# Performance work log

Measured on AMD Instinct MI355X. Metric: run time of the kernel, lower is better.

Reference implementation:

```python
"""Hybrid autoregressive decoder trunk: DEPTH layers, each
  x -> x + 1/2 * postnorm(SwiGLU(prenorm(x)))      macaron half-step FFN 1
    -> x + postnorm(HybridMixer(prenorm(x)))       parallel head groups (Hymba style)
    -> x + 1/2 * postnorm(SwiGLU(prenorm(x)))      macaron half-step FFN 2
HybridMixer: one combined input projection whose columns are partitioned among
  A) S5 complex-diagonal state-space groups (32 groups x 16 channels, 64 complex states per group,
     ZOH discretisation, associative scan over positions), Re(C s) + D u, then GELU + sigmoid GLU,
  B) gated DeltaNet heads (6 x 128) with short causal depthwise conv on q/k/v, per-head decay,
     chunked WY form, gated RMSNorm output,
  C) causal dilated sliding-window attention heads (6 x 128); every head evaluates the branches
     (window, dilation) = (128,1), (512,4), (2048,16) on keys gathered by stride; branch outputs are
     merged per position by their softmax denominators; a T5 relative-position bias table shared by
     all layers is added to the logits,
then per-group output normalisation, concatenation over head groups, one output projection.
Inputs: x (BATCH, SEQ, D_MODEL) float32 plus layer-stacked parameters (leading DEPTH axis) and
the shared relative-bias table (N_BUCKETS, ATTN_HEADS).
Output: (BATCH, SEQ, D_MODEL).
"""
import math
import jax
import jax.numpy as jnp
from jax import lax

D_MODEL = 2048
BATCH = 2
SEQ = 4096
DEPTH = 4

SSM_GROUPS = 32
SSM_CH = 16
SSM_STATE = 64
SSM_WIDTH = SSM_GROUPS * SSM_CH
SSM_DT_MIN = 1e-3
SSM_DT_MAX = 1e-1
DN_HEADS = 6
DN_HEAD_DIM = 128
DN_WIDTH = DN_HEADS * DN_HEAD_DIM
DN_CONV = 4
DN_CHUNK = 64
ATTN_HEADS = 6
ATTN_HEAD_DIM = 128
ATTN_WIDTH = ATTN_HEADS * ATTN_HEAD_DIM
DILATED_PAIRS = ((128, 1), (512, 4), (2048, 16))
ATTN_BLOCK = 128
N_BUCKETS = 32
REL_MAX_DIST = 2048
D_MIX = SSM_WIDTH + DN_WIDTH + ATTN_WIDTH
IN_SPLITS = (SSM_WIDTH, ATTN_WIDTH, ATTN_WIDTH, ATTN_WIDTH, 3 * DN_WIDTH, DN_WIDTH, DN_HEADS, DN_HEADS)
N_IN_COLS = SSM_WIDTH + 3 * ATTN_WIDTH + 4 * DN_WIDTH + 2 * DN_HEADS
D_FF = 5632
NORM_EPS = 1e-6
NEG_INF = -1e30


def rms_norm(x, gain):
    xf = x.astype(jnp.float32)
    y = xf * lax.rsqrt(jnp.mean(xf * xf, axis=-1, keepdims=True) + NORM_EPS)
    return (y * gain.astype(jnp.float32)).astype(x.dtype)


def l2_normalize(x):
    return x * lax.rsqrt(jnp.sum(x * x, axis=-1, keepdims=True) + NORM_EPS)


def swiglu(h, w_gate, w_up, w_down):
    return (jax.nn.silu(h @ w_gate) * (h @ w_up)) @ w_down


def causal_depthwise_conv(x, w):
    k_width, channels = w.shape
    return lax.conv_general_dilated(x, w[:, None, :], window_strides=(1,), padding=((k_width - 1, 0),),
                                    dimension_numbers=('NWC', 'WIO', 'NWC'), feature_group_count=channels)


def s5_layer(u, lam_re, lam_im, b_re, b_im, c_re, c_im, d_skip, log_dt, glu_w, glu_b):
    bsz, seq, _ = u.shape
    f32 = jnp.float32
    uf = u.astype(f32).reshape(bsz, seq, SSM_GROUPS, SSM_CH)
    lam = lax.complex(lam_re.astype(f32), lam_im.astype(f32))
    dt = jnp.exp(log_dt.astype(f32))[:, None]
    lam_bar = jnp.exp(lam * dt)
    b = lax.complex(b_re.astype(f32), b_im.astype(f32))
    b_bar = ((lam_bar - 1.0) / lam)[..., None] * b
    c = lax.complex(c_re.astype(f32), c_im.astype(f32))
    bu = jnp.einsum('gpc,bsgc->bsgp', b_bar, uf.astype(jnp.complex64))
    a = jnp.broadcast_to(lam_bar, bu.shape)

    def combine(e1, e2):
        a1, b1 = e1
        a2, b2 = e2
        return a1 * a2, a2 * b1 + b2

    _, states = lax.associative_scan(combine, (a, bu), axis=1)
    y = jnp.einsum('gcp,bsgp->bsgc', c, states).real + d_skip.astype(f32).reshape(SSM_GROUPS, SSM_CH) * uf
    y = jax.nn.gelu(y.reshape(bsz, seq, SSM_WIDTH))
    return y * jax.nn.sigmoid(y @ glu_w.astype(f32) + glu_b.astype(f32))


def to_chunks(t, chunk):
    bsz, seq, heads = t.shape[:3]
    t = t.reshape(bsz, seq // chunk, chunk, heads, *t.shape[3:])
    return jnp.moveaxis(t, 3, 1)


def gated_delta_rule(q, k, v, g, beta):
    bsz, seq, heads, dk = q.shape
    dv = v.shape[-1]
    q = to_chunks(q * dk ** -0.5, DN_CHUNK)
    k, v = to_chunks(k, DN_CHUNK), to_chunks(v, DN_CHUNK)
    g, beta = to_chunks(g, DN_CHUNK), to_chunks(beta, DN_CHUNK)
    gc = jnp.cumsum(g, axis=-1)
    idx = jnp.arange(DN_CHUNK)
    causal = idx[:, None] >= idx[None, :]
    strict = idx[:, None] > idx[None, :]
    decay = jnp.exp(jnp.where(causal, gc[..., :, None] - gc[..., None, :], NEG_INF))
    k_beta = k * beta[..., None]
    a_mat = jnp.where(strict, jnp.einsum('bhnck,bhnek->bhnce', k_beta, k) * decay, 0.0)
    eye = jnp.eye(DN_CHUNK, dtype=jnp.float32)
    t_inv = lax.linalg.triangular_solve(eye + a_mat, jnp.broadcast_to(eye, a_mat.shape),
                                        left_side=True, lower=True, unit_diagonal=True)
    u = jnp.einsum('bhnce,bhnev->bhncv', t_inv, v * beta[..., None])
    w = jnp.einsum('bhnce,bhnek->bhnck', t_inv, k_beta * jnp.exp(gc)[..., None])
    attn = jnp.einsum('bhnck,bhnek->bhnce', q, k) * decay
    q_dec = q * jnp.exp(gc)[..., None]
    k_tail = k * jnp.exp(gc[..., -1:] - gc)[..., None]
    chunk_decay = jnp.exp(gc[..., -1])
    xs = tuple(jnp.moveaxis(t, 2, 0) for t in (q_dec, k_tail, u, w, attn, chunk_decay))

    def step(state, inp):
        qd, kt, un, wn, an, dec = inp
        v_new = un - jnp.einsum('bhck,bhkv->bhcv', wn, state)
        o = jnp.einsum('bhck,bhkv->bhcv', qd, state) + jnp.einsum('bhce,bhev->bhcv', an, v_new)
        state = state * dec[..., None, None] + jnp.einsum('bhck,bhcv->bhkv', kt, v_new)
        return state, o

    state0 = jnp.zeros((bsz, heads, dk, dv), jnp.float32)
    _, o = lax.scan(step, state0, xs)
    o = jnp.moveaxis(o, 0, 2).reshape(bsz, heads, seq, dv)
    return jnp.swapaxes(o, 1, 2)


def t5_bucket(dist):
    max_exact = N_BUCKETS // 2
    d = jnp.maximum(dist, 1).astype(jnp.float32)
    large = max_exact + jnp.log(d / max_exact) / math.log(REL_MAX_DIST / max_exact) * (N_BUCKETS - max_exact)
    large = jnp.minimum(large.astype(jnp.int32), N_BUCKETS - 1)
    return jnp.where(dist < max_exact, dist, large)


def dilated_branch(q, k, v, rel_bias, window, dil):
    bsz, seq, heads, dh = q.shape
    blk = ATTN_BLOCK
    sub_len = seq // dil
    n_blocks = -(-sub_len // blk)
    sub_pad = n_blocks * blk

    def to_sub(t):
        t = t.astype(jnp.float32).reshape(bsz, sub_len, dil, heads, dh).transpose(0, 2, 1, 3, 4)
        return jnp.pad(t, ((0, 0), (0, 0), (0, sub_pad - sub_len), (0, 0), (0, 0)))

    def band(t):
        tp = jnp.pad(t, ((0, 0), (0, 0), (blk, 0), (0, 0), (0, 0)))
        prev = tp[:, :, :sub_pad].reshape(bsz, dil, n_blocks, blk, heads, dh)
        cur = tp[:, :, blk:].reshape(bsz, dil, n_blocks, blk, heads, dh)
        return jnp.concatenate([prev, cur], axis=3)

    qb = to_sub(q).reshape(bsz, dil, n_blocks, blk, heads, dh) * dh ** -0.5
    kb = band(to_sub(k))
    vb = band(to_sub(v))
    rel = blk + jnp.arange(blk)[:, None] - jnp.arange(2 * blk)[None, :]
    key_idx = jnp.arange(n_blocks)[:, None] * blk + jnp.arange(2 * blk)[None, :] - blk
    valid = ((rel >= 0) & (rel <= window // dil))[None] & (key_idx >= 0)[:, None, :]
    bias = jnp.moveaxis(rel_bias.astype(jnp.float32)[t5_bucket(jnp.maximum(rel, 0) * dil)], -1, 0)
    logits = jnp.einsum('bgnqhd,bgnkhd->bhgnqk', qb, kb) + bias[None, :, None, None]
    logits = jnp.where(valid[None, None, None], logits, NEG_INF)
    m = jnp.max(logits, axis=-1, keepdims=True)
    p = jnp.exp(logits - m)
    s = jnp.sum(p, axis=-1, keepdims=True)
    o = jnp.einsum('bhgnqk,bgnkhd->bgnqhd', p / s, vb)
    lse = (m + jnp.log(s))[..., 0].reshape(bsz, heads, dil, sub_pad)[..., :sub_len]
    o = o.reshape(bsz, dil, sub_pad, heads, dh)[:, :, :sub_len].transpose(0, 2, 1, 3, 4).reshape(bsz, seq, heads, dh)
    lse = lse.transpose(0, 3, 2, 1).reshape(bsz, seq, heads)
    return o, lse


def dilated_attention(q, k, v, rel_bias):
    outs, lses = [], []
    for window, dil in DILATED_PAIRS:
        o, lse = dilated_branch(q, k, v, rel_bias, window, dil)
        outs.append(o)
        lses.append(lse)
    weights = jax.nn.softmax(jnp.stack(lses, axis=0), axis=0)
    return jnp.einsum('gbsh,gbshd->bshd', weights, jnp.stack(outs, axis=0))


def hybrid_mixer(h, w_in, w_out, ssm_lambda_re, ssm_lambda_im, ssm_b_re, ssm_b_im, ssm_c_re, ssm_c_im,
                 ssm_d, ssm_log_dt, ssm_glu_w, ssm_glu_b, ssm_out_gain, dn_conv_w, dn_a_log, dn_dt_bias,
                 dn_norm_gain, attn_out_gain, rel_bias):
    bsz, seq, _ = h.shape
    f32 = jnp.float32
    proj = h @ w_in
    cuts = [sum(IN_SPLITS[:i + 1]) for i in range(len(IN_SPLITS) - 1)]
    u_ssm, a_q, a_k, a_v, dn_qkv, dn_z, dn_a, dn_b = jnp.split(proj, cuts, axis=-1)

    y_ssm = rms_norm(s5_layer(u_ssm, ssm_lambda_re, ssm_lambda_im, ssm_b_re, ssm_b_im, ssm_c_re, ssm_c_im,
                              ssm_d, ssm_log_dt, ssm_glu_w, ssm_glu_b), ssm_out_gain)

    qkv = jax.nn.silu(causal_depthwise_conv(dn_qkv, dn_conv_w)).astype(f32)
    d_q, d_k, d_v = [t.reshape(bsz, seq, DN_HEADS, DN_HEAD_DIM) for t in jnp.split(qkv, 3, axis=-1)]
    d_q, d_k = l2_normalize(d_q), l2_normalize(d_k)
    beta = jax.nn.sigmoid(dn_b.astype(f32))
    g = -jnp.exp(dn_a_log.astype(f32)) * jax.nn.softplus(dn_a.astype(f32) + dn_dt_bias.astype(f32))
    o_dn = gated_delta_rule(d_q, d_k, d_v, g, beta)
    o_dn = rms_norm(o_dn, dn_norm_gain) * jax.nn.silu(dn_z.astype(f32).reshape(bsz, seq, DN_HEADS, DN_HEAD_DIM))
    y_dn = o_dn.reshape(bsz, seq, DN_WIDTH)

    at_q, at_k, at_v = [t.reshape(bsz, seq, ATTN_HEADS, ATTN_HEAD_DIM) for t in (a_q, a_k, a_v)]
    o_at = dilated_attention(at_q, at_k, at_v, rel_bias).reshape(bsz, seq, ATTN_WIDTH)
    y_at = rms_norm(o_at, attn_out_gain)

    mix = jnp.concatenate([y_ssm.astype(h.dtype), y_dn.astype(h.dtype), y_at.astype(h.dtype)], axis=-1)
    return mix @ w_out


def setup_inputs(seed: int = 0) -> dict:
    key = jax.random.key(seed)
    ks = jax.random.split(key, 24)
    f32 = jnp.float32

    def nrm(k, shape, scale):
        return scale * jax.random.normal(k, shape, f32)

    x = jax.random.normal(ks[0], (BATCH, SEQ, D_MODEL), f32)
    norm_gains = 1.0 + nrm(ks[1], (DEPTH, 6, D_MODEL), 0.05)
    ffn_w_gate = nrm(ks[2], (DEPTH, 2, D_MODEL, D_FF), D_MODEL ** -0.5)
    ffn_w_up = nrm(ks[3], (DEPTH, 2, D_MODEL, D_FF), D_MODEL ** -0.5)
    ffn_w_down = nrm(ks[4], (DEPTH, 2, D_FF, D_MODEL), D_FF ** -0.5)
    w_in = nrm(ks[5], (DEPTH, D_MODEL, N_IN_COLS), D_MODEL ** -0.5)
    w_out = nrm(ks[6], (DEPTH, D_MIX, D_MODEL), D_MIX ** -0.5)
    n_idx = jnp.arange(SSM_STATE, dtype=f32)
    ssm_lambda_re = -0.5 + nrm(ks[7], (DEPTH, SSM_GROUPS, SSM_STATE), 0.01)
    ssm_lambda_im = math.pi * n_idx + nrm(ks[8], (DEPTH, SSM_GROUPS, SSM_STATE), 0.01)
    ssm_b_re = nrm(ks[9], (DEPTH, SSM_GROUPS, SSM_STATE, SSM_CH), (2 * SSM_CH) ** -0.5)
    ssm_b_im = nrm(ks[10], (DEPTH, SSM_GROUPS, SSM_STATE, SSM_CH), (2 * SSM_CH) ** -0.5)
    ssm_c_re = nrm(ks[11], (DEPTH, SSM_GROUPS, SSM_CH, SSM_STATE), (2 * SSM_STATE) ** -0.5)
    ssm_c_im = nrm(ks[12], (DEPTH, SSM_GROUPS, SSM_CH, SSM_STATE), (2 * SSM_STATE) ** -0.5)
    ssm_d = nrm(ks[13], (DEPTH, SSM_WIDTH), 1.0)
    ssm_log_dt = jax.random.uniform(ks[14], (DEPTH, SSM_GROUPS), f32, math.log(SSM_DT_MIN), math.log(SSM_DT_MAX))
    ssm_glu_w = nrm(ks[15], (DEPTH, SSM_WIDTH, SSM_WIDTH), SSM_WIDTH ** -0.5)
    ssm_glu_b = nrm(ks[16], (DEPTH, SSM_WIDTH), 0.02)
    ssm_out_gain = 1.0 + nrm(ks[17], (DEPTH, SSM_WIDTH), 0.05)
    dn_conv_w = nrm(ks[18], (DEPTH, DN_CONV, 3 * DN_WIDTH), DN_CONV ** -0.5)
    dn_a_log = jnp.log(jax.random.uniform(ks[19], (DEPTH, DN_HEADS), f32, 1.0, 16.0))
    dt = jnp.exp(jax.random.uniform(ks[20], (DEPTH, DN_HEADS), f32, math.log(1e-3), math.log(1e-1)))
    dn_dt_bias = dt + jnp.log(-jnp.expm1(-dt))
    dn_norm_gain = 1.0 + nrm(ks[21], (DEPTH, DN_HEAD_DIM), 0.05)
    attn_out_gain = 1.0 + nrm(ks[22], (DEPTH, ATTN_WIDTH), 0.05)
    rel_bias = nrm(ks[23], (N_BUCKETS, ATTN_HEADS), 0.5)
    return {'x': x, 'norm_gains': norm_gains, 'ffn_w_gate': ffn_w_gate, 'ffn_w_up': ffn_w_up,
            'ffn_w_down': ffn_w_down, 'w_in': w_in, 'w_out': w_out,
            'ssm_lambda_re': ssm_lambda_re, 'ssm_lambda_im': ssm_lambda_im,
            'ssm_b_re': ssm_b_re, 'ssm_b_im': ssm_b_im, 'ssm_c_re': ssm_c_re, 'ssm_c_im': ssm_c_im,
            'ssm_d': ssm_d, 'ssm_log_dt': ssm_log_dt, 'ssm_glu_w': ssm_glu_w, 'ssm_glu_b': ssm_glu_b,
            'ssm_out_gain': ssm_out_gain, 'dn_conv_w': dn_conv_w, 'dn_a_log': dn_a_log,
            'dn_dt_bias': dn_dt_bias, 'dn_norm_gain': dn_norm_gain, 'attn_out_gain': attn_out_gain,
            'rel_bias': rel_bias}


def reference(x, norm_gains, ffn_w_gate, ffn_w_up, ffn_w_down, w_in, w_out,
              ssm_lambda_re, ssm_lambda_im, ssm_b_re, ssm_b_im, ssm_c_re, ssm_c_im,
              ssm_d, ssm_log_dt, ssm_glu_w, ssm_glu_b, ssm_out_gain, dn_conv_w, dn_a_log,
              dn_dt_bias, dn_norm_gain, attn_out_gain, rel_bias):
    for l in range(DEPTH):
        gains = norm_gains[l]
        h = rms_norm(x, gains[0])
        x = x + 0.5 * rms_norm(swiglu(h, ffn_w_gate[l, 0], ffn_w_up[l, 0], ffn_w_down[l, 0]), gains[1])
        h = rms_norm(x, gains[2])
        mix = hybrid_mixer(h, w_in[l], w_out[l], ssm_lambda_re[l], ssm_lambda_im[l], ssm_b_re[l], ssm_b_im[l],
                           ssm_c_re[l], ssm_c_im[l], ssm_d[l], ssm_log_dt[l], ssm_glu_w[l], ssm_glu_b[l],
                           ssm_out_gain[l], dn_conv_w[l], dn_a_log[l], dn_dt_bias[l], dn_norm_gain[l],
                           attn_out_gain[l], rel_bias)
        x = x + rms_norm(mix, gains[3])
        h = rms_norm(x, gains[4])
        x = x + 0.5 * rms_norm(swiglu(h, ffn_w_gate[l, 1], ffn_w_up[l, 1], ffn_w_down[l, 1]), gains[5])
    return x
```

## Files before the change

### kernel.hip

```cpp
#include <hip/hip_runtime.h>
#include <cstdio>
#include <cstdint>
namespace pg8 {
#define PG8_LAS __attribute__((address_space(3)))
typedef unsigned short bf16_t;
typedef short bf16x8 __attribute__((ext_vector_type(8)));
typedef float f32x4 __attribute__((ext_vector_type(4)));
typedef unsigned u32x4 __attribute__((ext_vector_type(4)));
constexpr int BM = 256, BK = 64, HALF = 128, HTB = HALF * BK * 2  , STAGE_BYTES = 8 * HTB, NXCD = 8, WGM = 8;

__host__ __device__ __forceinline__ int lds_byte(int r, int c) { const int st = (r >> 4) * 2 + (c >> 5), rr = r & 15, cc = c & 31, ob = rr * 64 + cc * 2; return st * 1024 + (ob ^ (((ob >> 9) & 1) << 5)); }
__host__ __device__ __forceinline__ void stage_rc(int b, int& R, int& C) { const int st = b / 1024, sb = b % 1024, swz = sb ^ (((sb >> 9) & 1) << 5); R = (st >> 1) * 16 + swz / 64; C = (st & 1) * 32 + (swz % 64) / 2; }
__host__ __device__ __forceinline__ int perm32(int rho) { const int n = rho >> 4, i = rho & 15; return 8 * (i >> 2) + 4 * n + (i & 3); }

struct Unit { int pm, pn; };
struct Gemm { const bf16_t* A; const bf16_t* Bt; int M, N, K; };

struct StaticOrder {
    int nM, nN, nwg, G, c;
    __host__ __device__ void init(int M, int N, int G_, int c_) { nM = M / BM; nN = N / BM; nwg = nM * nN; G = G_; c = c_; }
    __host__ __device__ bool next(int i, Unit& u) const {
        const long L = (long)i * G + c; if (L >= nwg) return false;
        int wgid = (int)L; { const int q = nwg / NXCD, r = nwg % NXCD, xcd = wgid % NXCD, off = wgid / NXCD; wgid = (xcd < r ? xcd * (q + 1) : r * (q + 1) + (xcd - r) * q) + off; }
        const int nig = WGM * nN, gid = wgid / nig, fm = gid * WGM, gsz = (nM - fm) < WGM ? (nM - fm) : WGM;
        u.pm = fm + ((wgid % nig) % gsz); u.pn = (wgid % nig) / gsz; return true;
    }
    __device__ __forceinline__ void a_ready(const Unit&) const {}
    __device__ __forceinline__ void done(const Unit&) const {}
};

typedef float f32x2c __attribute__((ext_vector_type(2))); typedef __bf16 bf16x2c __attribute__((ext_vector_type(2)));
__device__ __forceinline__ unsigned cvt_pk_bf16(float lo, float hi) { const f32x2c v = {lo, hi}; return __builtin_bit_cast(unsigned, __builtin_convertvector(v, bf16x2c)); }
struct EpiF32 {
    static constexpr bool PERM = false, AFTER_DRAIN = false;
    float* C; int ldc;
    __device__ __forceinline__ void operator()(const f32x4 (&acc)[2][2][4][2], const Unit& u, int wr, int wc, int fr, int fq) const {
        const int row0 = u.pm * BM + wr * 64 + fr, col0 = u.pn * BM + wc * 32 + 4 * fq;
#pragma unroll
        for (int ai = 0; ai < 2; ++ai)
#pragma unroll
            for (int m = 0; m < 4; ++m) { float* rowp = C + (size_t)(row0 + ai * HALF + m * 16) * ldc + col0;
#pragma unroll
                for (int bj = 0; bj < 2; ++bj)
#pragma unroll
                    for (int n = 0; n < 2; ++n) *(f32x4*)(rowp + bj * HALF + n * 16) = acc[ai][bj][m][n]; }
    }
};
struct EpiBf16P {
    static constexpr bool PERM = true, AFTER_DRAIN = false;
    bf16_t* O; int ldc;
    __device__ __forceinline__ void operator()(const f32x4 (&acc)[2][2][4][2], const Unit& u, int wr, int wc, int fr, int fq) const {
        const int row0 = u.pm * BM + wr * 64 + fr, col0 = u.pn * BM + wc * 32 + 8 * fq;
#pragma unroll
        for (int ai = 0; ai < 2; ++ai)
#pragma unroll
            for (int m = 0; m < 4; ++m) { bf16_t* rowp = O + (size_t)(row0 + ai * HALF + m * 16) * ldc + col0;
#pragma unroll
                for (int bj = 0; bj < 2; ++bj) { const f32x4 v0 = acc[ai][bj][m][0], v1 = acc[ai][bj][m][1];
                    u32x4 w; w.x = cvt_pk_bf16(v0[0], v0[1]); w.y = cvt_pk_bf16(v0[2], v0[3]); w.z = cvt_pk_bf16(v1[0], v1[1]); w.w = cvt_pk_bf16(v1[2], v1[3]);
                    *(u32x4*)(rowp + bj * HALF) = w; } }
    }
};
struct EpiSwiGLU {
    static constexpr bool PERM = true, AFTER_DRAIN = false;
    bf16_t* O; int ldc;
    __device__ __forceinline__ static float silu_mul(float g, float u) { return g * u * __builtin_amdgcn_rcpf(1.0f + __builtin_amdgcn_exp2f(-1.44269504089f * g)); }
    __device__ __forceinline__ void operator()(const f32x4 (&acc)[2][2][4][2], const Unit& u, int wr, int wc, int fr, int fq) const {
        const int row0 = u.pm * BM + wr * 64 + fr, col0 = u.pn * HALF + wc * 32 + 8 * fq;
#pragma unroll
        for (int ai = 0; ai < 2; ++ai)
#pragma unroll
            for (int m = 0; m < 4; ++m) { bf16_t* rowp = O + (size_t)(row0 + ai * HALF + m * 16) * ldc + col0;
                const f32x4 g0 = acc[ai][0][m][0], g1 = acc[ai][0][m][1], u0 = acc[ai][1][m][0], u1 = acc[ai][1][m][1];
                u32x4 w; w.x = cvt_pk_bf16(silu_mul(g0[0], u0[0]), silu_mul(g0[1], u0[1])); w.y = cvt_pk_bf16(silu_mul(g0[2], u0[2]), silu_mul(g0[3], u0[3]));
                w.z = cvt_pk_bf16(silu_mul(g1[0], u1[0]), silu_mul(g1[1], u1[1])); w.w = cvt_pk_bf16(silu_mul(g1[2], u1[2]), silu_mul(g1[3], u1[3]));
                *(u32x4*)rowp = w; }
    }
};

template <class Epi, class Sched, bool ALIGN_EPI = false, bool SP2 = false>
__device__ __forceinline__ void gemm_phase(PG8_LAS unsigned char* lds, const Gemm g, const Sched& S, const Epi& E, int tid_in) {
    const int tid = tid_in, wid = __builtin_amdgcn_readfirstlane(tid >> 6), lane = tid & 63, wr = wid >> 2, wc = wid & 3, fr = lane & 15, fq = lane >> 4;
    const int K = g.K, nt = K / BK;
    unsigned voffA[2], voffB[2];
#pragma unroll
    for (int i = 0; i < 2; ++i) { int R, C; stage_rc(tid * 16 + i * 8192, R, C); const int Rb = Epi::PERM ? ((R & ~31) + perm32(R & 31)) : R;
        voffA[i] = (unsigned)(R * K + C) * 2u; voffB[i] = (unsigned)(Rb * K + C) * 2u; }
    const size_t kstep = (size_t)(BK * 2);
    const size_t hstep = (size_t)HALF * K * 2;
    const size_t tstep = 2 * hstep;
    const unsigned ldsw = (unsigned)wid * 1024u;
    const int aoff = lds_byte(wr * 64 + fr, fq * 8), boff = lds_byte(wc * 32 + fr, fq * 8);
#define PG8_SA(b, h) (((b) * 2 + (h)) * HTB)
#define PG8_SB(b, h) ((4 + (b) * 2 + (h)) * HTB)
#define PG8_STAGE(bufoff, gbase, voff) do { _Pragma("unroll") for (int _i = 0; _i < 2; ++_i) \
        __builtin_amdgcn_global_load_lds((const unsigned*)((const char*)(gbase) + (voff)[_i]), (PG8_LAS unsigned*)(lds + (bufoff) + ldsw + _i * 8192), 16, 0, 0); } while (0)
#define PG8_LDA(dst, b, h) do { _Pragma("unroll") for (int m = 0; m < 4; ++m) _Pragma("unroll") for (int k = 0; k < 2; ++k) dst[m][k] = *(const PG8_LAS bf16x8*)(lds + PG8_SA(b, h) + aoff + m * 2048 + k * 1024); } while (0)
#define PG8_LDB(dst, b, h) do { _Pragma("unroll") for (int n = 0; n < 2; ++n) _Pragma("unroll") for (int k = 0; k < 2; ++k) dst[n][k] = *(const PG8_LAS bf16x8*)(lds + PG8_SB(b, h) + boff + n * 2048 + k * 1024); } while (0)
#define PG8_MMA(ai, bj, At, Bt) do { __builtin_amdgcn_s_setprio(1); _Pragma("unroll") for (int m = 0; m < 4; ++m) _Pragma("unroll") for (int n = 0; n < 2; ++n) _Pragma("unroll") for (int k = 0; k < 2; ++k) \
        acc[ai][bj][m][n] = __builtin_amdgcn_mfma_f32_16x16x32_bf16(Bt[n][k], At[m][k], acc[ai][bj][m][n], 0, 0, 0); __builtin_amdgcn_s_setprio(0); } while (0)
#define PG8_WAIT_V(n) asm volatile("s_waitcnt vmcnt(" #n ")" ::: "memory")
#define PG8_WAIT_L(n) asm volatile("s_waitcnt lgkmcnt(" #n ")" ::: "memory")
#define PG8_BAR __builtin_amdgcn_s_barrier()
#define PG8_SCHED __builtin_amdgcn_sched_barrier(0)
    Unit cur, nxt; int ui = 0;
    if (!S.next(0, cur)) return;
    f32x4 acc[2][2][4][2];
#pragma unroll
    for (int a = 0; a < 2; ++a)
#pragma unroll
        for (int b = 0; b < 2; ++b)
#pragma unroll
            for (int m = 0; m < 4; ++m)
#pragma unroll
                for (int n = 0; n < 2; ++n) acc[a][b][m][n] = (f32x4){0.f, 0.f, 0.f, 0.f};
    bf16x8 At[4][2], B0[2][2], B1[2][2];
    const char* cA = (const char*)g.A + (size_t)cur.pm * tstep; const char* cB = (const char*)g.Bt + (size_t)cur.pn * tstep;
    S.a_ready(cur);
    if constexpr (SP2) {
        PG8_STAGE(PG8_SB(0, 0), cB, voffB); PG8_STAGE(PG8_SB(0, 1), cB + hstep, voffB); PG8_STAGE(PG8_SA(0, 0), cA, voffA); PG8_STAGE(PG8_SA(0, 1), cA + hstep, voffA);
        if (wr == 1) PG8_BAR;
        PG8_WAIT_V(2); PG8_BAR;
        PG8_STAGE(PG8_SB(1, 0), cB + kstep, voffB); PG8_STAGE(PG8_SA(1, 0), cA + kstep, voffA); PG8_STAGE(PG8_SB(1, 1), cB + hstep + kstep, voffB);
        PG8_WAIT_V(6); PG8_BAR;
    } else {
        PG8_STAGE(PG8_SB(0, 0), cB, voffB); PG8_STAGE(PG8_SA(0, 0), cA, voffA); PG8_STAGE(PG8_SB(0, 1), cB + hstep, voffB); PG8_STAGE(PG8_SA(0, 1), cA + hstep, voffA);
        if (wr == 1) PG8_BAR;
        PG8_WAIT_V(4); PG8_BAR;
        PG8_STAGE(PG8_SB(1, 0), cB + kstep, voffB); PG8_STAGE(PG8_SA(1, 0), cA + kstep, voffA); PG8_STAGE(PG8_SB(1, 1), cB + hstep + kstep, voffB);
        PG8_WAIT_V(6); PG8_BAR;
    }
    for (;;) {
        const bool has_next = S.next(ui + 1, nxt);
        const char* nA = has_next ? (const char*)g.A + (size_t)nxt.pm * tstep : cA; const char* nB = has_next ? (const char*)g.Bt + (size_t)nxt.pn * tstep : cB;
        for (int t = 0; t < nt; t += 2) {
            const bool last = (t == nt - 2);
            const char* a1 = cA + (size_t)(t + 1) * kstep;
            const char* a2 = last ? nA : cA + (size_t)(t + 2) * kstep; const char* b2 = last ? nB : cB + (size_t)(t + 2) * kstep;
            const char* a3 = a2 + kstep; const char* b3 = b2 + kstep;
            if (last && has_next) S.a_ready(nxt);
            if constexpr (SP2) {
            PG8_LDB(B0, 0, 0); PG8_LDB(B1, 0, 1); PG8_SCHED; PG8_LDA(At, 0, 0); PG8_STAGE(PG8_SA(1, 1), a1 + hstep, voffA);
            PG8_WAIT_V(8); PG8_WAIT_L(0); PG8_BAR; PG8_MMA(0, 0, At, B0); PG8_MMA(0, 1, At, B1); PG8_BAR; PG8_SCHED;
            PG8_LDA(At, 0, 1); PG8_STAGE(PG8_SB(0, 0), b2, voffB); PG8_STAGE(PG8_SB(0, 1), b2 + hstep, voffB); PG8_STAGE(PG8_SA(0, 0), a2, voffA);
            PG8_WAIT_V(8); PG8_WAIT_L(0); PG8_BAR; PG8_MMA(1, 0, At, B0); PG8_MMA(1, 1, At, B1); PG8_BAR; PG8_SCHED;
            PG8_LDB(B0, 1, 0); PG8_LDB(B1, 1, 1); PG8_SCHED; PG8_LDA(At, 1, 0); PG8_STAGE(PG8_SA(0, 1), a2 + hstep, voffA);
            PG8_WAIT_V(8); PG8_WAIT_L(0); PG8_BAR; PG8_MMA(0, 0, At, B0); PG8_MMA(0, 1, At, B1); PG8_BAR; PG8_SCHED;
            PG8_LDA(At, 1, 1); PG8_STAGE(PG8_SB(1, 0), b3, voffB); PG8_STAGE(PG8_SB(1, 1), b3 + hstep, voffB); PG8_STAGE(PG8_SA(1, 0), a3, voffA);
            PG8_WAIT_V(8); PG8_WAIT_L(0); PG8_BAR; PG8_MMA(1, 0, At, B0); PG8_MMA(1, 1, At, B1); PG8_BAR; PG8_SCHED;
            } else {
            PG8_LDB(B0, 0, 0); PG8_SCHED; PG8_LDA(At, 0, 0); PG8_STAGE(PG8_SA(1, 1), a1 + hstep, voffA);
            PG8_WAIT_L(8); PG8_BAR; PG8_WAIT_L(0); PG8_MMA(0, 0, At, B0); PG8_BAR; PG8_SCHED;
            PG8_LDB(B1, 0, 1); PG8_STAGE(PG8_SB(0, 0), b2, voffB);
            PG8_BAR; PG8_WAIT_L(0); PG8_MMA(0, 1, At, B1); PG8_BAR;
            PG8_LDA(At, 0, 1); PG8_STAGE(PG8_SA(0, 0), a2, voffA);
            PG8_BAR; PG8_WAIT_L(0); PG8_MMA(1, 0, At, B0); PG8_BAR; PG8_SCHED;
            PG8_STAGE(PG8_SB(0, 1), b2 + hstep, voffB);
            PG8_WAIT_V(6); PG8_BAR; PG8_MMA(1, 1, At, B1); PG8_BAR;
            PG8_LDB(B0, 1, 0); PG8_SCHED; PG8_LDA(At, 1, 0); PG8_STAGE(PG8_SA(0, 1), a2 + hstep, voffA);
            PG8_WAIT_L(8); PG8_BAR; PG8_WAIT_L(0); PG8_MMA(0, 0, At, B0); PG8_BAR; PG8_SCHED;
            PG8_LDB(B1, 1, 1); PG8_STAGE(PG8_SB(1, 0), b3, voffB);
            PG8_BAR; PG8_WAIT_L(0); PG8_MMA(0, 1, At, B1); PG8_BAR;
            PG8_LDA(At, 1, 1); PG8_STAGE(PG8_SA(1, 0), a3, voffA);
            PG8_BAR; PG8_WAIT_L(0); PG8_MMA(1, 0, At, B0); PG8_BAR; PG8_SCHED;
            PG8_STAGE(PG8_SB(1, 1), b3 + hstep, voffB);
            PG8_WAIT_V(6); PG8_BAR; PG8_MMA(1, 1, At, B1); PG8_BAR;
            }
        }
        if constexpr (ALIGN_EPI) { if (wr == 0) PG8_BAR; }
        if constexpr (!Epi::AFTER_DRAIN) { E(acc, cur, wr, wc, fr, fq); S.done(cur); }
        if (!has_next) break;
#pragma unroll
        for (int a = 0; a < 2; ++a)
#pragma unroll
            for (int b = 0; b < 2; ++b)
#pragma unroll
                for (int m = 0; m < 4; ++m)
#pragma unroll
                    for (int n = 0; n < 2; ++n) acc[a][b][m][n] = (f32x4){0.f, 0.f, 0.f, 0.f};
        cur = nxt; cA = nA; cB = nB; ++ui;
        if constexpr (ALIGN_EPI) { if (wr == 1) PG8_BAR; }
    }
    PG8_WAIT_V(0);
    if constexpr (!ALIGN_EPI) { if (wr == 0) PG8_BAR; }
    PG8_BAR;
    if constexpr (Epi::AFTER_DRAIN) { E.fused(acc, cur, wr, wc, fr, fq, lds, wid, lane); S.done(cur); }
#undef PG8_SA
#undef PG8_SB
#undef PG8_STAGE
#undef PG8_LDA
#undef PG8_LDB
#undef PG8_MMA
#undef PG8_WAIT_V
#undef PG8_WAIT_L
#undef PG8_BAR
#undef PG8_SCHED
}
}

#define LAS __attribute__((address_space(3)))
typedef unsigned short bf16_t;
typedef float f32x4 __attribute__((ext_vector_type(4)));
typedef float f32x2 __attribute__((ext_vector_type(2)));
typedef unsigned u32x4 __attribute__((ext_vector_type(4)));
typedef unsigned u32x2 __attribute__((ext_vector_type(2)));
constexpr int NWAVES = 8, NTHR = 512;
constexpr int D = 2048, SEQ = 4096, M = 8192, DEPTH = 4, DFF = 5632, NGU = 2 * DFF, NIN = 5900, NINP = 6144;
constexpr int PC_SSM = 0, PC_AQ = 512, PC_AK = 1280, PC_AV = 2048, PC_DQKV = 2816, PC_DZ = 5120, PC_DA = 5888, PC_DB = 5894;
constexpr float EPS = 1e-6f;
enum { I_X = 0, I_GAINS, I_WG, I_WU, I_WD, I_WIN, I_WOUT, I_LRE, I_LIM, I_BRE, I_BIM, I_CRE, I_CIM, I_SD, I_LOGDT, I_GLUW, I_GLUB, I_SGAIN, I_CONVW, I_ALOG, I_DTB, I_DNG, I_ATG, I_RELB, N_IN };
constexpr size_t MiB = 1ull << 20;
constexpr size_t WS_CTL = 0, CTL_ZERO_BYTES = 1 * MiB;
constexpr size_t WS_WGU = 1 * MiB;
constexpr size_t WS_WD = WS_WGU + 352 * MiB;
constexpr size_t WS_WIN = WS_WD + 176 * MiB;
constexpr size_t WS_WOUT = WS_WIN + 96 * MiB;
constexpr size_t WS_WGLU = WS_WOUT + 32 * MiB;
constexpr size_t WS_X = WS_WGLU + 2 * MiB;
constexpr size_t WS_H = WS_X + 64 * MiB;
constexpr size_t WS_ACT = WS_H + 32 * MiB;
constexpr size_t WS_Y = WS_ACT + 88 * MiB;
constexpr size_t WS_PROJ = WS_Y + 64 * MiB;
constexpr size_t WS_MIX = WS_PROJ + 192 * MiB;
constexpr size_t WS_SSME = WS_MIX + 32 * MiB;
constexpr size_t WS_YG = WS_SSME + 2 * MiB;
constexpr size_t WS_YGB = WS_YG + 16 * MiB;
constexpr size_t WS_Z = WS_YGB + 8 * MiB;
constexpr size_t WS_DQ = WS_Z + 16 * MiB;
constexpr size_t WS_DK = WS_DQ + 24 * MiB;
constexpr size_t WS_DV = WS_DK + 24 * MiB;
constexpr size_t WS_DO = WS_DV + 24 * MiB;
constexpr size_t WS_DBG = WS_DO + 24 * MiB;
constexpr size_t WS_DWN = WS_DQ;
constexpr size_t WS_DQD = WS_DWN + 12 * MiB;
constexpr size_t WS_DKT = WS_DQD + 12 * MiB;
constexpr size_t WS_DAT = WS_DKT + 12 * MiB;
constexpr size_t WS_DUD = WS_DAT + 6 * MiB;
constexpr size_t WS_DCD = WS_DUD + 24 * MiB;
static_assert(WS_DCD + 1 * MiB <= WS_DO, "DN overlay");
constexpr size_t WS_AO = WS_DBG + 1 * MiB;
constexpr size_t WS_ALSE = WS_AO + 72 * MiB;
constexpr size_t WS_DSS = WS_ALSE + 1 * MiB;
constexpr size_t WS_DVN = WS_DSS + 24 * MiB;
constexpr size_t WS_END = WS_DVN + 12 * MiB;
constexpr int CW_BAR = 4096;
constexpr int LDS_BYTES = 155648, MISC_OFF = LDS_BYTES - 256;

#define XB_TMO      128
#define XB_XCNT(j)  (256  + 64 * (j))
#define XB_XSUB(j)  (1280 + 64 * (j))
#define XB_XGEN(j)  (2304 + 64 * (j))
#define XB_TOP      3328
#define XB_TOPGEN   3392
#define XCD_BAR_WORDS 3456
#define XB_SPIN_CAP (1u << 18)

__device__ __forceinline__ unsigned xb_ld(unsigned* p)              { return __hip_atomic_load(p, __ATOMIC_RELAXED, __HIP_MEMORY_SCOPE_AGENT); }
__device__ __forceinline__ unsigned xb_add(unsigned* p, unsigned v) { return __hip_atomic_fetch_add(p, v, __ATOMIC_RELAXED, __HIP_MEMORY_SCOPE_AGENT); }
__device__ __forceinline__ unsigned xb_xcc_id() { return (unsigned)__builtin_amdgcn_s_getreg((3 << 11) | 20) & 0xFu; }
#define XB_SPIN(cond, bar) do { unsigned _sp = 0; while (cond) { __builtin_amdgcn_s_sleep(1); \
    if ((++_sp & 255u) == 0u) { if (xb_ld(&(bar)[XB_TMO])) break; if (_sp > XB_SPIN_CAP) { atomicAdd(&(bar)[XB_TMO], 1u); break; } } } } while (0)

struct XcdBarrier {
    unsigned* bar; unsigned x;
    volatile LAS unsigned* st;
};

__device__ __forceinline__ XcdBarrier xcd_barrier_post(unsigned* bar, volatile LAS unsigned* st) {
    XcdBarrier b; b.bar = bar; b.x = xb_xcc_id(); b.st = st;
    if (threadIdx.x == 0) (void)xb_add(&bar[XB_XCNT(b.x)], 1u);
    return b;
}
__device__ __forceinline__ void xcd_barrier_complete(unsigned* bar, unsigned x, unsigned& nloc, unsigned& nx) {
    const unsigned G = gridDim.x * gridDim.y * gridDim.z;
    unsigned sum, cnt, mine, sp = 0u;
    for (;;) {
        sum = 0u; cnt = 0u; mine = 0u;
#pragma unroll
        for (unsigned j = 0; j < 16; ++j) { const unsigned c = xb_ld(&bar[XB_XCNT(j)]); sum += c; cnt += (c > 0u) ? 1u : 0u; mine = (j == x) ? c : mine; }
        if (sum == G) break;
        __builtin_amdgcn_s_sleep(1);
        if ((++sp & 255u) == 0u) { if (xb_ld(&bar[XB_TMO])) break; if (sp > XB_SPIN_CAP) { atomicAdd(&bar[XB_TMO], 1u); break; } }
    }
    nloc = mine > 0u ? mine : 1u; nx = cnt > 0u ? cnt : 1u;
}

__device__ __forceinline__ void xcd_barrier(const XcdBarrier& b) {
    asm volatile("s_waitcnt vmcnt(0)" ::: "memory");
    __syncthreads();
    if (threadIdx.x == 0) {
        unsigned bz_ = 0; asm volatile("" : "+s"(bz_)); unsigned* bar = b.bar + bz_;
        __builtin_amdgcn_s_waitcnt(0);
        unsigned nloc = b.st[0], nx = b.st[1];
        if (nloc == 0u) { xcd_barrier_complete(bar, b.x, nloc, nx); b.st[0] = nloc; b.st[1] = nx; }
        const unsigned old = xb_add(&bar[XB_XSUB(b.x)], 1u);
        const unsigned gen = old / nloc;
        if (old + 1u == (gen + 1u) * nloc) {
            __builtin_amdgcn_fence(__ATOMIC_RELEASE, "agent");
            asm volatile("s_waitcnt vmcnt(0)" ::: "memory");
            const unsigned og = xb_add(&bar[XB_TOP], 1u);
            const unsigned tg = og / nx;
            if (og + 1u == (tg + 1u) * nx) xb_add(&bar[XB_TOPGEN], 1u);
            else XB_SPIN(xb_ld(&bar[XB_TOPGEN]) == tg, bar);
            __builtin_amdgcn_fence(__ATOMIC_ACQUIRE, "agent");
            xb_add(&bar[XB_XGEN(b.x)], 1u);
            asm volatile("s_waitcnt vmcnt(0)" ::: "memory");
        } else {
            XB_SPIN(xb_ld(&bar[XB_XGEN(b.x)]) == gen, bar);
            __builtin_amdgcn_fence(__ATOMIC_ACQUIRE, "agent");
            asm volatile("s_waitcnt vmcnt(0)" ::: "memory");
        }
    }
    __syncthreads();
}

struct Args { const float* in[24]; float* out; unsigned char* ws; int ph_lo, ph_hi; };
__device__ __forceinline__ float shx(int lane, float v, int o) { return __int_as_float(__builtin_amdgcn_ds_bpermute((lane ^ o) << 2, __float_as_int(v))); }
__device__ __forceinline__ float wave_sum(int lane, float v) {
#pragma unroll
    for (int o = 1; o < 64; o <<= 1) v += shx(lane, v, o);
    return v;
}
__device__ __forceinline__ float wave_max(int lane, float v) {
#pragma unroll
    for (int o = 1; o < 64; o <<= 1) v = fmaxf(v, shx(lane, v, o));
    return v;
}
__device__ __forceinline__ unsigned pk2(float lo, float hi) { return pg8::cvt_pk_bf16(lo, hi); }
__device__ __forceinline__ f32x4 zero_acc() { float z = 0.f; asm volatile("" : "+v"(z)); return (f32x4){z, z, z, z}; }
__device__ __forceinline__ float bf_lo(unsigned w) { return __uint_as_float(w << 16); }
__device__ __forceinline__ float bf_hi(unsigned w) { return __uint_as_float(w & 0xffff0000u); }
__device__ __forceinline__ float sigmoidf_(float x) { return 1.0f / (1.0f + expf(-x)); }
__device__ __forceinline__ float siluf_(float x) { return x / (1.0f + expf(-x)); }
#define LDS_WAIT() asm volatile("s_waitcnt lgkmcnt(0)" ::: "memory")

struct CvItem { const float* src; bf16_t* dst; int ldw, K, nvalid; };
__device__ __forceinline__ void cv_load(const CvItem& d, f32x4 (&r)[8], int lane) {
    if (d.nvalid == 32) { const int c4 = lane & 7, kr = lane >> 3;
#pragma unroll
        for (int i = 0; i < 8; ++i) r[i] = *(const f32x4*)(d.src + (size_t)(8 * i + kr) * d.ldw + 4 * c4); }
}
__device__ __forceinline__ void cv_finish(const CvItem& d, const f32x4 (&r)[8], LAS float* scr, int lane) {
    if (d.nvalid == 32) { const int c4 = lane & 7, kr = lane >> 3;
#pragma unroll
        for (int i = 0; i < 8; ++i) { const int kk = 8 * i + kr; scr[kk * 33 + 4 * c4] = r[i].x; scr[kk * 33 + 4 * c4 + 1] = r[i].y; scr[kk * 33 + 4 * c4 + 2] = r[i].z; scr[kk * 33 + 4 * c4 + 3] = r[i].w; } }
    else { const int c = lane & 31;
#pragma unroll 8
        for (int i = 0; i < 32; ++i) { const int kk = 2 * i + (lane >> 5); scr[kk * 33 + c] = (c < d.nvalid) ? d.src[(size_t)kk * d.ldw + c] : 0.f; } }
    LDS_WAIT(); asm volatile("" ::: "memory");
    const int c8 = lane & 7;
#pragma unroll
    for (int j = 0; j < 4; ++j) { const int n = (lane >> 3) + 8 * j; const LAS float* s = scr + (8 * c8) * 33 + n;
        u32x4 o; o.x = pk2(s[0 * 33], s[1 * 33]); o.y = pk2(s[2 * 33], s[3 * 33]); o.z = pk2(s[4 * 33], s[5 * 33]); o.w = pk2(s[6 * 33], s[7 * 33]);
        *(u32x4*)(d.dst + (size_t)n * d.K + 8 * c8) = o; }
    LDS_WAIT(); asm volatile("" ::: "memory");
}
__device__ __forceinline__ void rmsnorm_row_bf16(const float* xrow, const float* gain, bf16_t* orow, int lane) {
    f32x4 v[8]; float ss = 0.f;
#pragma unroll
    for (int j = 0; j < 8; ++j) { v[j] = ((const f32x4*)xrow)[lane + 64 * j]; ss += (v[j].x * v[j].x + v[j].y * v[j].y) + (v[j].z * v[j].z + v[j].w * v[j].w); }
    const float r = rsqrtf(wave_sum(lane, ss) * (1.f / D) + EPS);
#pragma unroll
    for (int j = 0; j < 8; ++j) { const f32x4 g = ((const f32x4*)gain)[lane + 64 * j]; u32x2 w; w.x = pk2(v[j].x * r * g.x, v[j].y * r * g.y); w.y = pk2(v[j].z * r * g.z, v[j].w * r * g.w);
        ((u32x2*)orow)[lane + 64 * j] = w; }
}
constexpr int CV_GU = 2 * 352 * 32, CV_D = 2 * 64 * 88, CV_IN = 192 * 32, CV_OUT = 64 * 32, CV_GLU = 16 * 8, CV_ITEMS = CV_GU + CV_D + CV_IN + CV_OUT + CV_GLU;
__device__ __forceinline__ CvItem cv_decode(const Args& a, unsigned char* ws, int L, int it) {
    int r = it; CvItem d;
    if (r < CV_GU) { const int mi = L * 2 + r / (352 * 32), q = r % (352 * 32), kb = q / 352, ng = q % 352, nd0 = 32 * ng, pn = nd0 >> 8, wi = nd0 & 255, bj = wi >> 7, i = wi & 127;
        d.src = (bj ? a.in[I_WU] : a.in[I_WG]) + (size_t)mi * D * DFF + (size_t)(64 * kb) * DFF + 128 * pn + i; d.ldw = DFF; d.nvalid = 32;
        d.dst = (bf16_t*)(ws + WS_WGU) + (size_t)mi * NGU * D + (size_t)nd0 * D + 64 * kb; d.K = D; return d; }
    r -= CV_GU;
    if (r < CV_D) { const int mi = L * 2 + r / (64 * 88), q = r % (64 * 88), kb = q / 64, ng = q % 64;
        d.src = a.in[I_WD] + (size_t)mi * DFF * D + (size_t)(64 * kb) * D + 32 * ng; d.ldw = D; d.nvalid = 32;
        d.dst = (bf16_t*)(ws + WS_WD) + (size_t)mi * D * DFF + (size_t)(32 * ng) * DFF + 64 * kb; d.K = DFF; return d; }
    r -= CV_D;
    if (r < CV_IN) { const int kb = r / 192, ng = r % 192; int nv = NIN - 32 * ng; nv = nv > 32 ? 32 : (nv < 0 ? 0 : nv);
        d.src = a.in[I_WIN] + (size_t)L * D * NIN + (size_t)(64 * kb) * NIN + 32 * ng; d.ldw = NIN; d.nvalid = nv;
        d.dst = (bf16_t*)(ws + WS_WIN) + (size_t)L * NINP * D + (size_t)(32 * ng) * D + 64 * kb; d.K = D; return d; }
    r -= CV_IN;
    if (r < CV_OUT) { const int kb = r / 64, ng = r % 64;
        d.src = a.in[I_WOUT] + (size_t)L * D * D + (size_t)(64 * kb) * D + 32 * ng; d.ldw = D; d.nvalid = 32;
        d.dst = (bf16_t*)(ws + WS_WOUT) + (size_t)L * D * D + (size_t)(32 * ng) * D + 64 * kb; d.K = D; return d; }
    r -= CV_OUT;
    { const int kb = r / 16, ng = r % 16;
        d.src = a.in[I_GLUW] + (size_t)L * 512 * 512 + (size_t)(64 * kb) * 512 + 32 * ng; d.ldw = 512; d.nvalid = 32;
        d.dst = (bf16_t*)(ws + WS_WGLU) + (size_t)L * 512 * 512 + (size_t)(32 * ng) * 512 + 64 * kb; d.K = 512; return d; }
}
__device__ __forceinline__ void cv_run(const Args& a, unsigned char* ws, int L, int first, int stride, int count, LAS float* scr, int lane) {
    if (count <= 0 || first >= CV_ITEMS) return;
    CvItem cur = cv_decode(a, ws, L, first); f32x4 r0[8], r1[8];
    cv_load(cur, r0, lane);
    for (int j = 0; j < count; ++j) {
        const int nit = first + (j + 1) * stride; const bool more = (j + 1 < count) && (nit < CV_ITEMS);
        CvItem nx = cur;
        if (more) { nx = cv_decode(a, ws, L, nit); cv_load(nx, r1, lane); }
        cv_finish(cur, r0, scr, lane);
        if (!more) break;
        cur = nx;
#pragma unroll
        for (int i = 0; i < 8; ++i) r0[i] = r1[i];
    }
}
__device__ __forceinline__ void p0_prologue(const Args& a, unsigned char* ws, LAS unsigned char* lds, int blk, int G, int tid) {
    const int lane = tid & 63, wave = __builtin_amdgcn_readfirstlane(tid >> 6), gw = blk * NWAVES + wave, ngw = G * NWAVES;
    LAS float* scr = (LAS float*)(lds + wave * 16384);
    cv_run(a, ws, 0, gw, ngw, (CV_ITEMS + ngw - 1) / ngw, scr, lane);
    for (int m = gw; m < M; m += ngw) rmsnorm_row_bf16(a.in[I_X] + (size_t)m * D, a.in[I_GAINS], (bf16_t*)(ws + WS_H) + (size_t)m * D, lane);
}
constexpr int CW_Q = 8192, CW_DONE = 8192 + 64 * 8;
__device__ __forceinline__ void conv_slot(const Args& a, unsigned char* ws, int L, int slot, unsigned target, LAS unsigned char* lds, volatile LAS unsigned* MISC, int tid) {
    if (L >= DEPTH) return;
    const int lane = tid & 63, wave = __builtin_amdgcn_readfirstlane(tid >> 6);
    unsigned* q = (unsigned*)(ws + WS_CTL) + CW_Q + 64 * L; unsigned* dn = (unsigned*)(ws + WS_CTL) + CW_DONE + 64 * slot;
    LAS float* scr = (LAS float*)(lds + wave * 16384);
    __syncthreads();
    if (target && tid == 0) __hip_atomic_fetch_add(dn, 1u, __ATOMIC_RELAXED, __HIP_MEMORY_SCOPE_AGENT);
    const unsigned nb = target ? 2u : 8u;
    for (;;) {
        if (tid == 0) { unsigned base = 0xffffffffu;
            if (!target || __hip_atomic_load(dn, __ATOMIC_RELAXED, __HIP_MEMORY_SCOPE_AGENT) < target) base = __hip_atomic_fetch_add(q, 8u * nb, __ATOMIC_RELAXED, __HIP_MEMORY_SCOPE_AGENT);
            MISC[16] = base; }
        __syncthreads();
        const unsigned base = MISC[16];
        __syncthreads();
        if (base >= (unsigned)CV_ITEMS) break;
        cv_run(a, ws, L, (int)base + wave, 8, (int)nb, scr, lane);
    }
}

__device__ __forceinline__ void bf8_to_f32(const u32x4 w, float (&o)[8]) { o[0] = bf_lo(w.x); o[1] = bf_hi(w.x); o[2] = bf_lo(w.y); o[3] = bf_hi(w.y); o[4] = bf_lo(w.z); o[5] = bf_hi(w.z); o[6] = bf_lo(w.w); o[7] = bf_hi(w.w); }
template <bool SRC_F32, bool DST_F32>
__device__ __forceinline__ void thin_phase(const void* xsrc, void* xdst, const bf16_t* y, const float* gpost, float scale, const float* gpre, bf16_t* h, int blk, int G, int tid) {
    const int lane = tid & 63, wave = __builtin_amdgcn_readfirstlane(tid >> 6), gw = blk * NWAVES + wave, ngw = G * NWAVES;
    for (int m = gw; m < M; m += ngw) {
        float yv[4][8], xv[4][8]; float ss = 0.f;
#pragma unroll
        for (int j = 0; j < 4; ++j) { bf8_to_f32(((const u32x4*)(y + (size_t)m * D))[lane + 64 * j], yv[j]);
            if (SRC_F32) { const f32x4 a0 = ((const f32x4*)((const float*)xsrc + (size_t)m * D))[(lane + 64 * j) * 2], a1 = ((const f32x4*)((const float*)xsrc + (size_t)m * D))[(lane + 64 * j) * 2 + 1];
                xv[j][0] = a0.x; xv[j][1] = a0.y; xv[j][2] = a0.z; xv[j][3] = a0.w; xv[j][4] = a1.x; xv[j][5] = a1.y; xv[j][6] = a1.z; xv[j][7] = a1.w; }
            else bf8_to_f32(((const u32x4*)((const bf16_t*)xsrc + (size_t)m * D))[lane + 64 * j], xv[j]);
#pragma unroll
            for (int i = 0; i < 8; ++i) ss += yv[j][i] * yv[j][i]; }
        const float r1 = rsqrtf(wave_sum(lane, ss) * (1.f / D) + EPS) * scale; float s2 = 0.f;
#pragma unroll
        for (int j = 0; j < 4; ++j) { const f32x4 g0 = ((const f32x4*)gpost)[(lane + 64 * j) * 2], g1 = ((const f32x4*)gpost)[(lane + 64 * j) * 2 + 1]; const float gg[8] = {g0.x, g0.y, g0.z, g0.w, g1.x, g1.y, g1.z, g1.w};
#pragma unroll
            for (int i = 0; i < 8; ++i) { xv[j][i] += yv[j][i] * r1 * gg[i]; s2 += xv[j][i] * xv[j][i]; }
            if (DST_F32) { ((f32x4*)((float*)xdst + (size_t)m * D))[(lane + 64 * j) * 2] = (f32x4){xv[j][0], xv[j][1], xv[j][2], xv[j][3]}; ((f32x4*)((float*)xdst + (size_t)m * D))[(lane + 64 * j) * 2 + 1] = (f32x4){xv[j][4], xv[j][5], xv[j][6], xv[j][7]}; }
            else { u32x4 w; w.x = pk2(xv[j][0], xv[j][1]); w.y = pk2(xv[j][2], xv[j][3]); w.z = pk2(xv[j][4], xv[j][5]); w.w = pk2(xv[j][6], xv[j][7]); ((u32x4*)((bf16_t*)xdst + (size_t)m * D))[lane + 64 * j] = w; } }
        if (h) { const float r2 = rsqrtf(wave_sum(lane, s2) * (1.f / D) + EPS);
#pragma unroll
            for (int j = 0; j < 4; ++j) { const f32x4 g0 = ((const f32x4*)gpre)[(lane + 64 * j) * 2], g1 = ((const f32x4*)gpre)[(lane + 64 * j) * 2 + 1];
                u32x4 w; w.x = pk2(xv[j][0] * r2 * g0.x, xv[j][1] * r2 * g0.y); w.y = pk2(xv[j][2] * r2 * g0.z, xv[j][3] * r2 * g0.w); w.z = pk2(xv[j][4] * r2 * g1.x, xv[j][5] * r2 * g1.y); w.w = pk2(xv[j][6] * r2 * g1.z, xv[j][7] * r2 * g1.w);
                ((u32x4*)(h + (size_t)m * D))[lane + 64 * j] = w; } }
    }
}

__device__ __forceinline__ void ssm_lambda(const Args& a, int l, int g, int p, float& ar, float& ai, float& cr, float& ci) {
    const float lr = a.in[I_LRE][(l * 32 + g) * 64 + p], li = a.in[I_LIM][(l * 32 + g) * 64 + p], dt = expf(a.in[I_LOGDT][l * 32 + g]);
    const float x = lr * dt, yy = li * dt; float sn, cs; sincosf(yy, &sn, &cs); const float mag = expf(x);
    ar = mag * cs; ai = mag * sn;
    const float sh = sinf(0.5f * yy); const float er = expm1f(x) * cs - 2.f * sh * sh, ei = ai;
    const float den = 1.f / (lr * lr + li * li); cr = (er * lr + ei * li) * den; ci = (ei * lr - er * li) * den;
}
__device__ __forceinline__ void ssm_local(const Args& a, unsigned char* ws, int l, int blk, int G, int tid, LAS unsigned char* lds) {
    const int lane = tid & 63, wave = __builtin_amdgcn_readfirstlane(tid >> 6), gw = blk * NWAVES + wave, ngw = G * NWAVES;
    const bf16_t* proj = (const bf16_t*)(ws + WS_PROJ); f32x2* E = (f32x2*)(ws + WS_SSME);
    LAS f32x4* ubuf = (LAS f32x4*)(lds + wave * 4096);
    for (int wu = gw; wu < 4096; wu += ngw) {
        const int b = wu >> 11, g = (wu >> 6) & 31, ch = wu & 63;
        const bf16_t* up = proj + (size_t)(b * SEQ + ch * 64) * NINP + PC_SSM + g * 16;
        const u32x4 ub0 = *(const u32x4*)(up + (size_t)lane * NINP), ub1 = *(const u32x4*)(up + (size_t)lane * NINP + 8);
        float ar, ai, cr, ci; ssm_lambda(a, l, g, lane, ar, ai, cr, ci);
        float bbr[16], bbi[16];
        { const f32x4* br = (const f32x4*)(a.in[I_BRE] + ((size_t)(l * 32 + g) * 64 + lane) * 16); const f32x4* bi = (const f32x4*)(a.in[I_BIM] + ((size_t)(l * 32 + g) * 64 + lane) * 16);
#pragma unroll
          for (int q = 0; q < 4; ++q) { const f32x4 x = br[q], y = bi[q];
#pragma unroll
              for (int e = 0; e < 4; ++e) { bbr[4 * q + e] = cr * x[e] - ci * y[e]; bbi[4 * q + e] = cr * y[e] + ci * x[e]; } } }
        { float t0[8], t1[8]; bf8_to_f32(ub0, t0); bf8_to_f32(ub1, t1);
          ubuf[lane * 4 + 0] = (f32x4){t0[0], t0[1], t0[2], t0[3]}; ubuf[lane * 4 + 1] = (f32x4){t0[4], t0[5], t0[6], t0[7]}; ubuf[lane * 4 + 2] = (f32x4){t1[0], t1[1], t1[2], t1[3]}; ubuf[lane * 4 + 3] = (f32x4){t1[4], t1[5], t1[6], t1[7]}; }
        LDS_WAIT(); asm volatile("" ::: "memory");
        f32x2 bb[16];
#pragma unroll
        for (int e = 0; e < 16; ++e) bb[e] = (f32x2){bbr[e], bbi[e]};
        f32x2 sv = {0.f, 0.f}; const f32x2 la = {ar, ar}, lb = {-ai, ai};
        for (int tg = 0; tg < 8; ++tg) { f32x4 ug[8][4];
#pragma unroll
            for (int tt = 0; tt < 8; ++tt)
#pragma unroll
                for (int q = 0; q < 4; ++q) ug[tt][q] = ubuf[(tg * 8 + tt) * 4 + q];
            __builtin_amdgcn_sched_barrier(0);
#pragma unroll
            for (int tt = 0; tt < 8; ++tt) { f32x2 bu0 = {0.f, 0.f}, bu1 = {0.f, 0.f};
#pragma unroll
                for (int q = 0; q < 4; ++q) { const f32x4 u = ug[tt][q];
                    bu0 += bb[4 * q + 0] * (f32x2){u[0], u[0]}; bu1 += bb[4 * q + 1] * (f32x2){u[1], u[1]}; bu0 += bb[4 * q + 2] * (f32x2){u[2], u[2]}; bu1 += bb[4 * q + 3] * (f32x2){u[3], u[3]}; }
                sv = la * sv + lb * (f32x2){sv.y, sv.x} + (bu0 + bu1); } }
        E[(size_t)wu * 64 + lane] = sv;
        LDS_WAIT(); asm volatile("" ::: "memory");
    }
}
__device__ __forceinline__ float gelu_tanh(float y) { return 0.5f * y * (1.0f + tanhf(0.7978845608028654f * (y + 0.044715f * y * y * y))); }
typedef short bf16x8s __attribute__((ext_vector_type(8)));
constexpr int SSM_WLDS = 4096 + 16 * 288;
__device__ __forceinline__ void ssm_final_unit(const Args& a, unsigned char* ws, int l, int wu, LAS unsigned char* wlds, int lane) {
    const bf16_t* proj = (const bf16_t*)(ws + WS_PROJ); const f32x2* E = (const f32x2*)(ws + WS_SSME);
    float* YG = (float*)(ws + WS_YG); bf16_t* YGB = (bf16_t*)(ws + WS_YGB);
    LAS f32x4* ubuf = (LAS f32x4*)wlds; LAS unsigned char* sH = wlds + 4096;
    const int b = wu >> 11, g = (wu >> 6) & 31, ch = wu & 63, fr = lane & 15, q4 = lane >> 4;
    const size_t row0 = (size_t)b * SEQ + ch * 64;
    const bf16_t* up = proj + row0 * NINP + PC_SSM + g * 16;
    const u32x4 ub0 = *(const u32x4*)(up + (size_t)lane * NINP), ub1 = *(const u32x4*)(up + (size_t)lane * NINP + 8);
    float ar, ai, cr, ci; ssm_lambda(a, l, g, lane, ar, ai, cr, ci);
    f32x2 bb[16];
    { const f32x4* br = (const f32x4*)(a.in[I_BRE] + ((size_t)(l * 32 + g) * 64 + lane) * 16); const f32x4* bi = (const f32x4*)(a.in[I_BIM] + ((size_t)(l * 32 + g) * 64 + lane) * 16);
#pragma unroll
      for (int q = 0; q < 4; ++q) { const f32x4 x = br[q], y = bi[q];
#pragma unroll
          for (int e = 0; e < 4; ++e) bb[4 * q + e] = (f32x2){cr * x[e] - ci * y[e], cr * y[e] + ci * x[e]}; } }
    bf16x8s Ah[4], Al[4];
    { const float* cre = a.in[I_CRE] + ((size_t)(l * 32 + g) * 16 + fr) * 64 + 4 * q4; const float* cim = a.in[I_CIM] + ((size_t)(l * 32 + g) * 16 + fr) * 64 + 4 * q4;
#pragma unroll
      for (int ks = 0; ks < 4; ++ks) { const f32x4 xr = *(const f32x4*)(cre + 16 * ks), xi = *(const f32x4*)(cim + 16 * ks);
          const float v[8] = {xr[0], -xi[0], xr[1], -xi[1], xr[2], -xi[2], xr[3], -xi[3]}; u32x4 wh, wl; unsigned hh[4], ll[4];
#pragma unroll
          for (int i = 0; i < 4; ++i) { hh[i] = pk2(v[2 * i], v[2 * i + 1]); ll[i] = pk2(v[2 * i] - bf_lo(hh[i]), v[2 * i + 1] - bf_hi(hh[i])); }
          wh.x = hh[0]; wh.y = hh[1]; wh.z = hh[2]; wh.w = hh[3]; wl.x = ll[0]; wl.y = ll[1]; wl.z = ll[2]; wl.w = ll[3];
          Ah[ks] = __builtin_bit_cast(bf16x8s, wh); Al[ks] = __builtin_bit_cast(bf16x8s, wl); } }
    { float t0[8], t1[8]; bf8_to_f32(ub0, t0); bf8_to_f32(ub1, t1);
      ubuf[lane * 4 + 0] = (f32x4){t0[0], t0[1], t0[2], t0[3]}; ubuf[lane * 4 + 1] = (f32x4){t0[4], t0[5], t0[6], t0[7]}; ubuf[lane * 4 + 2] = (f32x4){t1[0], t1[1], t1[2], t1[3]}; ubuf[lane * 4 + 3] = (f32x4){t1[4], t1[5], t1[6], t1[7]}; }
    float pr = ar, pi = ai;
#pragma unroll
    for (int q = 0; q < 6; ++q) { const float nr = pr * pr - pi * pi, ni = 2.f * pr * pi; pr = nr; pi = ni; }
    float sr = 0.f, si = 0.f;
    { const f32x2* e = E + (size_t)(wu - ch) * 64 + lane;
      for (int m0 = 0; m0 < ch; m0 += 16) { f32x2 ev[16];
#pragma unroll
          for (int i = 0; i < 16; ++i) { const int mm = m0 + i < ch ? m0 + i : ch - 1; ev[i] = e[(size_t)mm * 64]; }
#pragma unroll
          for (int i = 0; i < 16; ++i) if (m0 + i < ch) { const float nr = pr * sr - pi * si + ev[i].x, ni = pr * si + pi * sr + ev[i].y; sr = nr; si = ni; } } }
    const f32x4 dsk = *(const f32x4*)(a.in[I_SD] + l * 512 + g * 16 + 4 * q4);
    f32x2 sv = {sr, si}; const f32x2 la = {ar, ar}, lb = {-ai, ai};
    LDS_WAIT(); asm volatile("" ::: "memory");
    for (int tile = 0; tile < 4; ++tile) {
#pragma unroll
        for (int hg = 0; hg < 2; ++hg) { f32x4 ug[8][4];
#pragma unroll
            for (int tt = 0; tt < 8; ++tt)
#pragma unroll
                for (int q = 0; q < 4; ++q) ug[tt][q] = ubuf[(tile * 16 + hg * 8 + tt) * 4 + q];
            __builtin_amdgcn_sched_barrier(0);
#pragma unroll
            for (int tt = 0; tt < 8; ++tt) { f32x2 bu0 = {0.f, 0.f}, bu1 = {0.f, 0.f};
#pragma unroll
                for (int q = 0; q < 4; ++q) { const f32x4 u = ug[tt][q];
                    bu0 += bb[4 * q + 0] * (f32x2){u[0], u[0]}; bu1 += bb[4 * q + 1] * (f32x2){u[1], u[1]}; bu0 += bb[4 * q + 2] * (f32x2){u[2], u[2]}; bu1 += bb[4 * q + 3] * (f32x2){u[3], u[3]}; }
                sv = la * sv + lb * (f32x2){sv.y, sv.x} + (bu0 + bu1);
                *(LAS unsigned*)(sH + (hg * 8 + tt) * 288 + lane * 4) = pk2(sv.x, sv.y); } }
        LDS_WAIT(); asm volatile("" ::: "memory");
        bf16x8s Bh[4];
#pragma unroll
        for (int ks = 0; ks < 4; ++ks) Bh[ks] = *(const LAS bf16x8s*)(sH + fr * 288 + ks * 64 + q4 * 16);
        const f32x4 u4 = ubuf[(tile * 16 + fr) * 4 + q4];
        f32x4 acc = zero_acc(), acc2 = zero_acc();
#pragma unroll
        for (int ks = 0; ks < 4; ++ks) { acc = __builtin_amdgcn_mfma_f32_16x16x32_bf16(Ah[ks], Bh[ks], acc, 0, 0, 0); acc2 = __builtin_amdgcn_mfma_f32_16x16x32_bf16(Al[ks], Bh[ks], acc2, 0, 0, 0); }
        acc = acc + acc2;
        f32x4 vo;
#pragma unroll
        for (int r = 0; r < 4; ++r) { const float yv = acc[r] + dsk[r] * u4[r];
            const float zz = 0.7978845608028654f * (yv + 0.044715f * yv * yv * yv), th = 1.0f - 2.0f * __builtin_amdgcn_rcpf(__expf(2.0f * zz) + 1.0f); vo[r] = 0.5f * yv * (1.0f + th); }
        const size_t oidx = (row0 + tile * 16 + fr) * 512 + g * 16 + 4 * q4;
        *(f32x4*)(YG + oidx) = vo; u32x2 wb; wb.x = pk2(vo[0], vo[1]); wb.y = pk2(vo[2], vo[3]); *(u32x2*)(YGB + oidx) = wb;
        LDS_WAIT(); asm volatile("" ::: "memory");
    }
}

__device__ __forceinline__ void mix_phase(const Args& a, unsigned char* ws, int l, int blk, int G, int tid) {
    const int lane = tid & 63, wave = __builtin_amdgcn_readfirstlane(tid >> 6), gw = blk * NWAVES + wave, ngw = G * NWAVES;
    const bf16_t* proj = (const bf16_t*)(ws + WS_PROJ); const float* YG = (const float*)(ws + WS_YG); const float* Z = (const float*)(ws + WS_Z);
    const float* DO = (const float*)(ws + WS_DO); const bf16_t* AO = (const bf16_t*)(ws + WS_AO); const float* ALSE = (const float*)(ws + WS_ALSE);
    bf16_t* MIX = (bf16_t*)(ws + WS_MIX);
    const float* glub = a.in[I_GLUB] + l * 512; const float* sg = a.in[I_SGAIN] + l * 512; const float* dng = a.in[I_DNG] + l * 128; const float* atg = a.in[I_ATG] + l * 768;
    for (int m = gw; m < M; m += ngw) {
        const f32x4* yp = (const f32x4*)(YG + (size_t)m * 512 + 8 * lane); const f32x4* zp = (const f32x4*)(Z + (size_t)m * 512 + 8 * lane);
        const f32x4 y0 = yp[0], y1 = yp[1], z0 = zp[0], z1 = zp[1];
        f32x2 od[6]; unsigned zw[6], aw[6][3]; float ls[6][3];
#pragma unroll
        for (int h = 0; h < 6; ++h) { od[h] = *(const f32x2*)(DO + (size_t)m * 768 + h * 128 + 2 * lane); zw[h] = *(const unsigned*)(proj + (size_t)m * NINP + PC_DZ + h * 128 + 2 * lane);
#pragma unroll
            for (int g3 = 0; g3 < 3; ++g3) { ls[h][g3] = ALSE[((size_t)g3 * M + m) * 8 + h]; aw[h][g3] = *(const unsigned*)(AO + ((size_t)g3 * M + m) * 768 + h * 128 + 2 * lane); } }
        const f32x4* bp = (const f32x4*)(glub + 8 * lane); const f32x4 b0 = bp[0], b1 = bp[1];
        float red[8];
        float v[8];
#pragma unroll
        for (int e = 0; e < 4; ++e) { v[e] = y0[e] * sigmoidf_(z0[e] + b0[e]); v[4 + e] = y1[e] * sigmoidf_(z1[e] + b1[e]); }
        red[0] = 0.f;
#pragma unroll
        for (int e = 0; e < 8; ++e) red[0] += v[e] * v[e];
#pragma unroll
        for (int h = 0; h < 6; ++h) red[1 + h] = od[h].x * od[h].x + od[h].y * od[h].y;
        float oa[6][2]; red[7] = 0.f;
#pragma unroll
        for (int h = 0; h < 6; ++h) { const float mx = fmaxf(ls[h][0], fmaxf(ls[h][1], ls[h][2])); const float w0 = __expf(ls[h][0] - mx), w1 = __expf(ls[h][1] - mx), w2 = __expf(ls[h][2] - mx), inv = 1.f / (w0 + w1 + w2);
            oa[h][0] = (w0 * bf_lo(aw[h][0]) + w1 * bf_lo(aw[h][1]) + w2 * bf_lo(aw[h][2])) * inv; oa[h][1] = (w0 * bf_hi(aw[h][0]) + w1 * bf_hi(aw[h][1]) + w2 * bf_hi(aw[h][2])) * inv;
            red[7] += oa[h][0] * oa[h][0] + oa[h][1] * oa[h][1]; }
#pragma unroll
        for (int o = 1; o < 64; o <<= 1) {
#pragma unroll
            for (int i = 0; i < 8; ++i) red[i] += shx(lane, red[i], o); }
        { const float r = rsqrtf(red[0] * (1.f / 512.f) + EPS); const f32x4* gp = (const f32x4*)(sg + 8 * lane); const f32x4 g0 = gp[0], g1 = gp[1];
          u32x4 w; w.x = pk2(v[0] * r * g0.x, v[1] * r * g0.y); w.y = pk2(v[2] * r * g0.z, v[3] * r * g0.w); w.z = pk2(v[4] * r * g1.x, v[5] * r * g1.y); w.w = pk2(v[6] * r * g1.z, v[7] * r * g1.w);
          *(u32x4*)(MIX + (size_t)m * D + 8 * lane) = w; }
        { const f32x2 g = *(const f32x2*)(dng + 2 * lane);
#pragma unroll
          for (int h = 0; h < 6; ++h) { const float r = rsqrtf(red[1 + h] * (1.f / 128.f) + EPS);
              *(unsigned*)(MIX + (size_t)m * D + 512 + h * 128 + 2 * lane) = pk2(od[h].x * r * g.x * siluf_(bf_lo(zw[h])), od[h].y * r * g.y * siluf_(bf_hi(zw[h]))); } }
        { const float r = rsqrtf(red[7] * (1.f / 768.f) + EPS);
#pragma unroll
          for (int h = 0; h < 6; ++h) { const f32x2 g = *(const f32x2*)(atg + h * 128 + 2 * lane);
              *(unsigned*)(MIX + (size_t)m * D + 1280 + h * 128 + 2 * lane) = pk2(oa[h][0] * r * g.x, oa[h][1] * r * g.y); } }
    }
}

typedef pg8::StaticOrder GemmOrder;
typedef short bf16x8 __attribute__((ext_vector_type(8)));
__device__ __forceinline__ int kperm(int k) { return (k & ~31) + 8 * ((k & 15) >> 2) + 4 * ((k >> 4) & 1) + (k & 3); }
__device__ __forceinline__ bf16x8 pack8(const f32x4 a, const f32x4 b) { u32x4 w; w.x = pk2(a[0], a[1]); w.y = pk2(a[2], a[3]); w.z = pk2(b[0], b[1]); w.w = pk2(b[2], b[3]); return __builtin_bit_cast(bf16x8, w); }
constexpr int DP_KS = 0, DP_VS = 33024, DP_QS = 66048, DP_KB = 99072, DP_QB = 117504, DP_MISC = 135936, DP_ATL = 137216, DP_AP = 68;
template <int C, int E0> __device__ __forceinline__ void dn_solve_batch(const LAS float* Amv, const float (&x)[64], float& s0, float& s1, float& s2, float& s3) {
    constexpr int NP = (C + 3) / 4, NB = (NP - E0) < 8 ? (NP - E0) : 8;
    if constexpr (NB > 0) { f32x4 av[NB];
#pragma unroll
        for (int i = 0; i < NB; ++i) av[i] = *(const LAS f32x4*)(Amv + C * DP_AP + 4 * (E0 + i));
        __builtin_amdgcn_sched_barrier(0);
#pragma unroll
        for (int i = 0; i < NB; ++i) { constexpr int dummy = 0; (void)dummy; const int e4 = E0 + i;
            if (4 * e4 + 0 < C) s0 -= av[i][0] * x[4 * e4 + 0]; if (4 * e4 + 1 < C) s1 -= av[i][1] * x[4 * e4 + 1];
            if (4 * e4 + 2 < C) s2 -= av[i][2] * x[4 * e4 + 2]; if (4 * e4 + 3 < C) s3 -= av[i][3] * x[4 * e4 + 3]; }
        __builtin_amdgcn_sched_barrier(0); }
}
template <int C> __device__ __forceinline__ void dn_solve_rows(const LAS float* Amv, float (&x)[64]) {
    if constexpr (C < 64) { float s0 = x[C], s1 = 0.f, s2 = 0.f, s3 = 0.f;
        dn_solve_batch<C, 0>(Amv, x, s0, s1, s2, s3); dn_solve_batch<C, 8>(Amv, x, s0, s1, s2, s3);
        x[C] = (s0 + s1) + (s2 + s3);
        dn_solve_rows<C + 1>(Amv, x); }
}
__device__ __forceinline__ void dn_chunk_prep(const Args& a, unsigned char* ws, int l, int unit, LAS unsigned char* lds, int tid_in) {
    int tid = tid_in; asm volatile("" : "+v"(tid));
    const int lane = tid & 63, wave = __builtin_amdgcn_readfirstlane(tid >> 6), q4 = lane >> 4, fr = lane & 15;
    const bf16_t* proj = (const bf16_t*)(ws + WS_PROJ);
    const int bh = unit >> 6, n = unit & 63, b = bh / 6, h = bh % 6, t0 = n * 64; const size_t row0 = (size_t)b * SEQ + t0;
    LAS float* ks = (LAS float*)(lds + DP_KS); LAS float* vs = (LAS float*)(lds + DP_VS); LAS float* qs = (LAS float*)(lds + DP_QS);
    LAS unsigned char* kb = lds + DP_KB; LAS unsigned char* qb = lds + DP_QB; LAS float* gcs = (LAS float*)(lds + DP_MISC); LAS float* bes = gcs + 64; LAS float* egs = gcs + 128; LAS float* eks = gcs + 192;
    bf16_t* WN = (bf16_t*)(ws + WS_DWN) + (size_t)unit * 8192; bf16_t* QD = (bf16_t*)(ws + WS_DQD) + (size_t)unit * 8192; bf16_t* KT = (bf16_t*)(ws + WS_DKT) + (size_t)unit * 8192;
    bf16_t* AT = (bf16_t*)(ws + WS_DAT) + (size_t)unit * 4096; float* UD = (float*)(ws + WS_DUD) + (size_t)unit * 8192; float* CD = (float*)(ws + WS_DCD);
    const float* cw = a.in[I_CONVW] + (size_t)l * 4 * 2304;
    __syncthreads();
    { const int d2 = tid & 63, c0 = 8 * (tid >> 6); unsigned xin[3][11]; float wv[3][4][2];
#pragma unroll
      for (int w3 = 0; w3 < 3; ++w3) { const int chn = w3 * 768 + h * 128 + 2 * d2;
#pragma unroll
          for (int i = 0; i < 4; ++i) { const f32x2 w2 = *(const f32x2*)(cw + i * 2304 + chn); wv[w3][i][0] = w2.x; wv[w3][i][1] = w2.y; }
#pragma unroll
          for (int i = 0; i < 11; ++i) xin[w3][i] = (t0 + c0 - 3 + i >= 0) ? *(const unsigned*)(proj + (row0 + c0 - 3 + i) * NINP + PC_DQKV + chn) : 0u; }
#pragma unroll
      for (int w3 = 0; w3 < 3; ++w3) { LAS float* dst = w3 == 0 ? qs : (w3 == 1 ? ks : vs);
#pragma unroll
          for (int c = 0; c < 8; ++c) {
              const float a0 = wv[w3][0][0] * bf_lo(xin[w3][c]) + wv[w3][1][0] * bf_lo(xin[w3][c + 1]) + wv[w3][2][0] * bf_lo(xin[w3][c + 2]) + wv[w3][3][0] * bf_lo(xin[w3][c + 3]);
              const float a1 = wv[w3][0][1] * bf_hi(xin[w3][c]) + wv[w3][1][1] * bf_hi(xin[w3][c + 1]) + wv[w3][2][1] * bf_hi(xin[w3][c + 2]) + wv[w3][3][1] * bf_hi(xin[w3][c + 3]);
              dst[(c0 + c) * 129 + 2 * d2] = a0 * __builtin_amdgcn_rcpf(1.0f + __builtin_amdgcn_exp2f(-1.44269504089f * a0));
              dst[(c0 + c) * 129 + 2 * d2 + 1] = a1 * __builtin_amdgcn_rcpf(1.0f + __builtin_amdgcn_exp2f(-1.44269504089f * a1)); } } }
    if (wave == 0) { const size_t row = row0 + lane; const float av = __uint_as_float((unsigned)proj[row * NINP + PC_DA + h] << 16), bv = __uint_as_float((unsigned)proj[row * NINP + PC_DB + h] << 16);
        const float x = av + a.in[I_DTB][l * 6 + h]; const float sp = fmaxf(x, 0.f) + log1pf(expf(-fabsf(x))); float g = -expf(a.in[I_ALOG][l * 6 + h]) * sp;
#pragma unroll
        for (int o = 1; o < 64; o <<= 1) { const float t = __int_as_float(__builtin_amdgcn_ds_bpermute(((lane - o) & 63) << 2, __float_as_int(g))); if (lane >= o) g += t; }
        const float glast = __int_as_float(__builtin_amdgcn_readlane(__float_as_int(g), 63));
        gcs[lane] = g; bes[lane] = sigmoidf_(bv); egs[lane] = expf(g); eks[lane] = expf(glast - g); if (lane == 63) CD[unit] = expf(g); }
    __syncthreads();
    { const int c = wave * 8 + (lane >> 3), sg = lane & 7; float qv[16], kv[16]; float sq = 0.f, sk = 0.f;
#pragma unroll
      for (int i = 0; i < 16; ++i) { qv[i] = qs[c * 129 + 16 * sg + i]; kv[i] = ks[c * 129 + 16 * sg + i]; sq += qv[i] * qv[i]; sk += kv[i] * kv[i]; }
#pragma unroll
      for (int o = 1; o < 8; o <<= 1) { sq += shx(lane, sq, o); sk += shx(lane, sk, o); }
      const float qsc = rsqrtf(sq + EPS) * 0.08838834764831845f, ksc = rsqrtf(sk + EPS);
#pragma unroll
      for (int i = 0; i < 16; ++i) { qv[i] *= qsc; kv[i] *= ksc; qs[c * 129 + 16 * sg + i] = qv[i]; ks[c * 129 + 16 * sg + i] = kv[i]; }
      u32x4 w0, w1; w0.x = pk2(qv[0], qv[1]); w0.y = pk2(qv[2], qv[3]); w0.z = pk2(qv[4], qv[5]); w0.w = pk2(qv[6], qv[7]); w1.x = pk2(qv[8], qv[9]); w1.y = pk2(qv[10], qv[11]); w1.z = pk2(qv[12], qv[13]); w1.w = pk2(qv[14], qv[15]);
      *(LAS u32x4*)(qb + c * 288 + sg * 32) = w0; *(LAS u32x4*)(qb + c * 288 + sg * 32 + 16) = w1;
      w0.x = pk2(kv[0], kv[1]); w0.y = pk2(kv[2], kv[3]); w0.z = pk2(kv[4], kv[5]); w0.w = pk2(kv[6], kv[7]); w1.x = pk2(kv[8], kv[9]); w1.y = pk2(kv[10], kv[11]); w1.z = pk2(kv[12], kv[13]); w1.w = pk2(kv[14], kv[15]);
      *(LAS u32x4*)(kb + c * 288 + sg * 32) = w0; *(LAS u32x4*)(kb + c * 288 + sg * 32 + 16) = w1; }
    __syncthreads();
#pragma unroll
    for (int i = 0; i < 2; ++i) { const int pi = tid + NTHR * i, c = pi >> 4, pc = pi & 15, s0 = (pc >> 2) * 32 + 4 * (pc & 3); float v[8];
#pragma unroll
        for (int j = 0; j < 4; ++j) { v[j] = qs[c * 129 + s0 + j]; v[4 + j] = qs[c * 129 + s0 + 16 + j]; }
        const float sc = egs[c]; u32x4 w; w.x = pk2(v[0] * sc, v[1] * sc); w.y = pk2(v[2] * sc, v[3] * sc); w.z = pk2(v[4] * sc, v[5] * sc); w.w = pk2(v[6] * sc, v[7] * sc);
        *(u32x4*)(QD + c * 128 + pc * 8) = w; }
#pragma unroll
    for (int i = 0; i < 2; ++i) { const int pi = tid + NTHR * i, dk = pi >> 3, pc = pi & 7, c0 = (pc >> 2) * 32 + 4 * (pc & 3); float v[8], e[8];
#pragma unroll
        for (int j = 0; j < 4; ++j) { v[j] = ks[(c0 + j) * 129 + dk]; v[4 + j] = ks[(c0 + 16 + j) * 129 + dk]; e[j] = eks[c0 + j]; e[4 + j] = eks[c0 + 16 + j]; }
        u32x4 w; w.x = pk2(v[0] * e[0], v[1] * e[1]); w.y = pk2(v[2] * e[2], v[3] * e[3]); w.z = pk2(v[4] * e[4], v[5] * e[5]); w.w = pk2(v[6] * e[6], v[7] * e[7]);
        *(u32x4*)(KT + dk * 64 + pc * 8) = w; }
    __syncthreads();
    LAS float* Am = qs;
    for (int job = wave; job < 32; job += NWAVES) { const int kind = job >> 4, ti = (job >> 2) & 3, tj = job & 3;
        f32x4 acc = zero_acc();
        if (ti >= tj) { const LAS unsigned char* ab = (kind ? qb : kb) + (16 * ti + fr) * 288 + q4 * 16; const LAS unsigned char* bb = kb + (16 * tj + fr) * 288 + q4 * 16;
#pragma unroll
            for (int k4 = 0; k4 < 4; ++k4) acc = __builtin_amdgcn_mfma_f32_16x16x32_bf16(*(const LAS bf16x8*)(ab + k4 * 64), *(const LAS bf16x8*)(bb + k4 * 64), acc, 0, 0, 0); }
        const int e = 16 * tj + fr; const float ge = gcs[e];
#pragma unroll
        for (int r = 0; r < 4; ++r) { const int c = 16 * ti + 4 * q4 + r; const float dec = expf(fminf(gcs[c] - ge, 0.f));
            if (kind == 0) { Am[c * DP_AP + e] = (c > e) ? bes[c] * acc[r] * dec : 0.f; }
            else { *(LAS bf16_t*)(lds + DP_ATL + c * 144 + kperm(e) * 2) = (bf16_t)(pk2((c >= e) ? acc[r] * dec : 0.f, 0.f) & 0xffffu); } } }
    __syncthreads();
    { const int c = tid >> 3, pc = tid & 7; *(u32x4*)(AT + c * 64 + pc * 8) = *(const LAS u32x4*)(lds + DP_ATL + c * 144 + pc * 16); }
    if (tid < 256) { const int col = tid & 127; const bool isw = tid >= 128; float x[64]; int zoff = 0; asm volatile("" : "+v"(zoff));
        const LAS float* Amv = Am + zoff;
        { const LAS float* src = (isw ? ks : vs) + col; const LAS f32x4* b4p = (const LAS f32x4*)(bes + zoff); const LAS f32x4* e4p = (const LAS f32x4*)(egs + zoff);
#pragma unroll
          for (int c = 0; c < 64; ++c) x[c] = src[c * 129];
#pragma unroll
          for (int g4 = 0; g4 < 4; ++g4) { f32x4 b4[4], e4[4];
#pragma unroll
              for (int i = 0; i < 4; ++i) { b4[i] = b4p[4 * g4 + i]; e4[i] = e4p[4 * g4 + i]; }
#pragma unroll
              for (int c = 0; c < 16; ++c) x[16 * g4 + c] = x[16 * g4 + c] * b4[c >> 2][c & 3] * (isw ? e4[c >> 2][c & 3] : 1.0f); } }
        dn_solve_rows<1>(Amv, x);
        if (!isw) { const int s8 = col >> 4, f = col & 15;
#pragma unroll
            for (int mt = 0; mt < 4; ++mt)
#pragma unroll
                for (int qq = 0; qq < 4; ++qq) *(f32x4*)(UD + ((size_t)((s8 * 4 + mt) * 64 + qq * 16 + f)) * 4) = (f32x4){x[16 * mt + 4 * qq], x[16 * mt + 4 * qq + 1], x[16 * mt + 4 * qq + 2], x[16 * mt + 4 * qq + 3]}; }
        else { const int p = kperm(col);
#pragma unroll
            for (int c = 0; c < 64; ++c) *(LAS bf16_t*)(kb + c * 288 + p * 2) = (bf16_t)(pk2(-x[c], 0.f) & 0xffffu); } }
    __syncthreads();
#pragma unroll
    for (int i = 0; i < 2; ++i) { const int pi = tid + NTHR * i, c = pi >> 4, pc = pi & 15; *(u32x4*)(WN + c * 128 + pc * 8) = *(const LAS u32x4*)(kb + c * 288 + pc * 16); }
}
constexpr int DS2_WN = 0, DS2_KT = 18432, DS2_BYTES = 38912;
__device__ __forceinline__ void dn_scan_wg2(unsigned char* ws, int bh, int half, LAS unsigned char* lds, int tid) {
    const int lane = tid & 63, wv = __builtin_amdgcn_readfirstlane(tid >> 6), s8 = half * 4 + (wv & 3), q4 = lane >> 4, fr = lane & 15; const bool cw = wv < 4;
    const f32x4 z4 = {0.f, 0.f, 0.f, 0.f};
    f32x4 S[8]; bf16x8 Sb[4];
#pragma unroll
    for (int i = 0; i < 8; ++i) S[i] = z4;
#pragma unroll
    for (int i = 0; i < 4; ++i) Sb[i] = pack8(z4, z4);
    const int r16a = tid >> 4, pc16 = tid & 15, r8a = tid >> 3, pc8 = tid & 7;
    const unsigned char* gWN = ws + WS_DWN + (size_t)bh * 64 * 16384; const unsigned char* gKT = ws + WS_DKT + (size_t)bh * 64 * 16384;
    const f32x4* gUD = (const f32x4*)(ws + WS_DUD) + ((size_t)bh * 64 * 8 + s8) * 256 + lane;
    bf16x8* gSS = (bf16x8*)(ws + WS_DSS) + ((size_t)bh * 64 * 8 + s8) * 256 + lane; bf16x8* gVN = (bf16x8*)(ws + WS_DVN) + ((size_t)bh * 64 * 8 + s8) * 128 + lane;
    u32x4 st[4]; f32x4 udn[4]; float decn;
    const float* gCD = (const float*)(ws + WS_DCD) + bh * 64;
#define DN_LOAD2(n_) do { const size_t o16 = (size_t)(n_) * 16384; \
        st[0] = *(const u32x4*)(gWN + o16 + r16a * 256 + pc16 * 16); st[1] = *(const u32x4*)(gWN + o16 + (r16a + 32) * 256 + pc16 * 16); \
        st[2] = *(const u32x4*)(gKT + o16 + r8a * 128 + pc8 * 16); st[3] = *(const u32x4*)(gKT + o16 + (r8a + 64) * 128 + pc8 * 16); \
        decn = gCD[n_]; \
        if (cw) { _Pragma("unroll") for (int mt = 0; mt < 4; ++mt) udn[mt] = gUD[(size_t)(n_) * 2048 + mt * 64]; } } while (0)
    DN_LOAD2(0);
    const LAS unsigned char* aW = lds + DS2_WN + fr * 288 + q4 * 16; const LAS unsigned char* aK = lds + DS2_KT + fr * 160 + q4 * 16;
    for (int n = 0; n < 64; ++n) {
        __syncthreads();
        *(LAS u32x4*)(lds + DS2_WN + r16a * 288 + pc16 * 16) = st[0]; *(LAS u32x4*)(lds + DS2_WN + (r16a + 32) * 288 + pc16 * 16) = st[1];
        *(LAS u32x4*)(lds + DS2_KT + r8a * 160 + pc8 * 16) = st[2]; *(LAS u32x4*)(lds + DS2_KT + (r8a + 64) * 160 + pc8 * 16) = st[3];
        f32x4 vn[4];
#pragma unroll
        for (int mt = 0; mt < 4; ++mt) vn[mt] = udn[mt];
        const float dec = decn;
        if (cw) {
#pragma unroll
        for (int i = 0; i < 4; ++i) gSS[(size_t)n * 2048 + i * 64] = Sb[i]; }
        { const int nn = n + 1 < 64 ? n + 1 : 63; DN_LOAD2(nn); }
        __syncthreads();
        if (cw) {
        bf16x8 fw[16], fk[16];
#pragma unroll
        for (int i = 0; i < 16; ++i) fw[i] = *(const LAS bf16x8*)(aW + (i >> 2) * 16 * 288 + (i & 3) * 64);
        __builtin_amdgcn_sched_barrier(0);
#pragma unroll
        for (int k4 = 0; k4 < 4; ++k4)
#pragma unroll
            for (int mt = 0; mt < 4; ++mt) vn[mt] = __builtin_amdgcn_mfma_f32_16x16x32_bf16(fw[mt * 4 + k4], Sb[k4], vn[mt], 0, 0, 0);
        __builtin_amdgcn_sched_barrier(0);
#pragma unroll
        for (int i = 0; i < 16; ++i) fk[i] = *(const LAS bf16x8*)(aK + (i >> 1) * 16 * 160 + (i & 1) * 64);
#pragma unroll
        for (int t8 = 0; t8 < 8; ++t8) S[t8] = S[t8] * dec;
        bf16x8 Vb[2]; Vb[0] = pack8(vn[0], vn[1]); Vb[1] = pack8(vn[2], vn[3]);
        gVN[(size_t)n * 1024] = Vb[0]; gVN[(size_t)n * 1024 + 64] = Vb[1];
        __builtin_amdgcn_sched_barrier(0);
#pragma unroll
        for (int k2 = 0; k2 < 2; ++k2)
#pragma unroll
            for (int t8 = 0; t8 < 8; ++t8) S[t8] = __builtin_amdgcn_mfma_f32_16x16x32_bf16(fk[t8 * 2 + k2], Vb[k2], S[t8], 0, 0, 0);
#pragma unroll
        for (int i = 0; i < 4; ++i) Sb[i] = pack8(S[2 * i], S[2 * i + 1]);
        }
    }
#undef DN_LOAD2
    __syncthreads();
}
__device__ __forceinline__ void dn_out_unit(unsigned char* ws, int unit, int tid) {
    const int lane = tid & 63, s8 = __builtin_amdgcn_readfirstlane(tid >> 6), q4 = lane >> 4, fr = lane & 15;
    const int bh = unit >> 6, n = unit & 63, b = bh / 6, h = bh % 6;
    const bf16_t* qd = (const bf16_t*)(ws + WS_DQD) + (size_t)unit * 8192 + fr * 128 + q4 * 8; const bf16_t* at = (const bf16_t*)(ws + WS_DAT) + (size_t)unit * 4096 + fr * 64 + q4 * 8;
    const bf16x8* gSS = (const bf16x8*)(ws + WS_DSS) + ((size_t)unit * 8 + s8) * 256 + lane; const bf16x8* gVN = (const bf16x8*)(ws + WS_DVN) + ((size_t)unit * 8 + s8) * 128 + lane;
    bf16x8 Sb[4], Vb[2], fq[16], fa[8];
#pragma unroll
    for (int i = 0; i < 4; ++i) Sb[i] = gSS[i * 64];
    Vb[0] = gVN[0]; Vb[1] = gVN[64];
#pragma unroll
    for (int i = 0; i < 16; ++i) fq[i] = *(const bf16x8*)(qd + (i >> 2) * 2048 + (i & 3) * 32);
#pragma unroll
    for (int i = 0; i < 8; ++i) fa[i] = *(const bf16x8*)(at + (i >> 1) * 1024 + (i & 1) * 32);
    __builtin_amdgcn_sched_barrier(0);
    f32x4 o[4]; float* DO = (float*)(ws + WS_DO);
#pragma unroll
    for (int mt = 0; mt < 4; ++mt) o[mt] = zero_acc();
#pragma unroll
    for (int k4 = 0; k4 < 4; ++k4)
#pragma unroll
        for (int mt = 0; mt < 4; ++mt) o[mt] = __builtin_amdgcn_mfma_f32_16x16x32_bf16(fq[mt * 4 + k4], Sb[k4], o[mt], 0, 0, 0);
#pragma unroll
    for (int k2 = 0; k2 < 2; ++k2)
#pragma unroll
        for (int mt = 0; mt < 4; ++mt) o[mt] = __builtin_amdgcn_mfma_f32_16x16x32_bf16(fa[mt * 2 + k2], Vb[k2], o[mt], 0, 0, 0);
#pragma unroll
    for (int mt = 0; mt < 4; ++mt) { float* orow = DO + ((size_t)b * SEQ + n * 64 + 16 * mt + 4 * q4) * 768 + h * 128 + 16 * s8 + fr;
#pragma unroll
        for (int r = 0; r < 4; ++r) orow[(size_t)r * 768] = o[mt][r]; }
}

typedef short s16x4 __attribute__((ext_vector_type(4)));
constexpr int A2_K = 0, A2_V = 73728, A2_BIAS = 147456, A2_P = 288;
__device__ __forceinline__ s16x4 tr_read(const LAS unsigned char* p) { return __builtin_bit_cast(s16x4, __builtin_amdgcn_ds_read_tr16_b64_v4i16((LAS s16x4*)p)); }
__device__ __forceinline__ void attn_unit_mfma(const Args& a, unsigned char* ws, int unit, LAS unsigned char* lds, int tid) {
    const int lane = tid & 63, w = __builtin_amdgcn_readfirstlane(tid >> 6), q4 = lane >> 4, fr = lane & 15;
    const bf16_t* proj = (const bf16_t*)(ws + WS_PROJ);
    const int gi = unit / 384, rem = unit % 384, b = rem / 192, h = (rem >> 5) % 6, idx = rem & 31;
    const int dl = gi == 0 ? 1 : (gi == 1 ? 4 : 16), r = idx % dl, qb = idx / dl, i0 = qb * 128;
    bf16_t* AO = (bf16_t*)(ws + WS_AO) + (size_t)gi * M * 768; float* ALSE = (float*)(ws + WS_ALSE) + (size_t)gi * M * 8;
    LAS unsigned char* Kl = lds + A2_K; LAS unsigned char* Vl = lds + A2_V; LAS float* biasT = (LAS float*)(lds + A2_BIAS);
    __syncthreads();
    { u32x4 kw[8], vw[8];
#pragma unroll
      for (int i = 0; i < 8; ++i) { const int it = tid + NTHR * i, kk = it >> 4, c8 = it & 15, j = i0 - 128 + kk; const int jj = j < 0 ? 0 : j;
          const size_t row = (size_t)b * SEQ + (size_t)jj * dl + r; kw[i] = *(const u32x4*)(proj + row * NINP + PC_AK + h * 128 + 8 * c8); vw[i] = *(const u32x4*)(proj + row * NINP + PC_AV + h * 128 + 8 * c8); }
#pragma unroll
      for (int i = 0; i < 8; ++i) { const int it = tid + NTHR * i, kk = it >> 4, c8 = it & 15;
          *(LAS u32x4*)(Kl + kk * A2_P + c8 * 16) = kw[i]; *(LAS u32x4*)(Vl + kk * A2_P + c8 * 16) = vw[i]; } }
    if (tid < 129) { const int dist = tid * dl; int bucket;
        if (dist < 16) bucket = dist; else { const float lg = 16.f + logf((float)dist / 16.f) / 4.852030263919617f * 16.f; bucket = (int)lg; bucket = bucket > 31 ? 31 : bucket; }
        biasT[tid] = a.in[I_RELB][bucket * 6 + h]; }
    const size_t qrow = (size_t)b * SEQ + (size_t)(i0 + 16 * w + fr) * dl + r;
    bf16x8 Qf[4];
    { const bf16_t* qp = proj + qrow * NINP + PC_AQ + h * 128 + 8 * q4;
#pragma unroll
      for (int ks = 0; ks < 4; ++ks) Qf[ks] = *(const bf16x8*)(qp + 32 * ks); }
    __syncthreads();
    f32x4 sc9[9]; float mx = -1e30f;
#pragma unroll
    for (int t = 0; t < 9; ++t) { f32x4 acc = zero_acc(); const LAS unsigned char* kr = Kl + (16 * (w + t) + fr) * A2_P + q4 * 16;
#pragma unroll
        for (int ks = 0; ks < 4; ++ks) acc = __builtin_amdgcn_mfma_f32_16x16x32_bf16(*(const LAS bf16x8*)(kr + ks * 64), Qf[ks], acc, 0, 0, 0);
#pragma unroll
        for (int e = 0; e < 4; ++e) { const int rel = 128 + fr - 16 * t - 4 * q4 - e, kl = 16 * (w + t) + 4 * q4 + e; const bool valid = (rel >= 0) && (rel <= 128) && (i0 - 128 + kl >= 0);
            const float s = valid ? acc[e] * 0.08838834764831845f + biasT[rel < 0 ? 0 : (rel > 128 ? 128 : rel)] : -1e30f; acc[e] = s; mx = fmaxf(mx, s); }
        sc9[t] = acc; }
    mx = fmaxf(mx, shx(lane, mx, 16)); mx = fmaxf(mx, shx(lane, mx, 32));
    float sum = 0.f;
#pragma unroll
    for (int t = 0; t < 9; ++t)
#pragma unroll
        for (int e = 0; e < 4; ++e) { const float p = __expf(sc9[t][e] - mx); sc9[t][e] = p; sum += p; }
    sum += shx(lane, sum, 16); sum += shx(lane, sum, 32);
    f32x4 o[8];
#pragma unroll
    for (int dt = 0; dt < 8; ++dt) o[dt] = zero_acc();
    const f32x4 z4 = {0.f, 0.f, 0.f, 0.f};
#pragma unroll
    for (int s = 0; s < 5; ++s) { const bf16x8 Pf = pack8(sc9[2 * s], s < 4 ? sc9[2 * s + 1] : z4);
        const LAS unsigned char* v0 = Vl + (16 * w + 32 * s + 4 * q4 + (fr >> 2)) * A2_P + 8 * (fr & 3); const LAS unsigned char* v1 = s < 4 ? v0 + 16 * A2_P : v0;
#pragma unroll
        for (int dt = 0; dt < 8; ++dt) { const s16x4 lo = tr_read(v0 + dt * 32), hi = tr_read(v1 + dt * 32);
            const bf16x8 Vf = {lo[0], lo[1], lo[2], lo[3], hi[0], hi[1], hi[2], hi[3]};
            o[dt] = __builtin_amdgcn_mfma_f32_16x16x32_bf16(Vf, Pf, o[dt], 0, 0, 0); } }
    const float inv = 1.f / sum;
    bf16_t* orow = AO + qrow * 768 + h * 128 + 4 * q4;
#pragma unroll
    for (int dt = 0; dt < 8; ++dt) { u32x2 w; w.x = pk2(o[dt][0] * inv, o[dt][1] * inv); w.y = pk2(o[dt][2] * inv, o[dt][3] * inv); *(u32x2*)(orow + 16 * dt) = w; }
    if (q4 == 0) ALSE[qrow * 8 + h] = mx + logf(sum);
}

constexpr int PH_PER_LAYER = 13, NPH = 1 + PH_PER_LAYER * DEPTH;
__global__ void __launch_bounds__(NTHR, 2) fwd_kernel(Args args) {
    extern __shared__ __attribute__((aligned(16))) unsigned char lds_raw[];
    LAS unsigned char* lds = (LAS unsigned char*)lds_raw;
    volatile LAS unsigned* MISC = (volatile LAS unsigned*)(lds + MISC_OFF);
    const int tid = threadIdx.x;
    const int G = gridDim.x, blk = blockIdx.x;
    const int lo = args.ph_lo, hi = args.ph_hi;
    unsigned char* ws = args.ws;
    if (tid < 64) MISC[tid] = 0u;
    __syncthreads();
    XcdBarrier bar; bar.bar = (unsigned*)(ws + WS_CTL) + CW_BAR; bar.x = 0; bar.st = nullptr;
    if (hi - lo > 1) bar = xcd_barrier_post((unsigned*)(ws + WS_CTL) + CW_BAR, MISC + 8);
#define IN(k) (lo <= (k) && (k) < hi)
#define FRESH() int tidl = tid; unsigned wz_ = 0; asm volatile("" : "+v"(tidl), "+s"(wz_)); unsigned char* wsl = ws + wz_
#define SEAM(k) do { if (IN(k) && IN((k) + 1)) xcd_barrier(bar); } while (0)

    if (IN(0)) { FRESH(); p0_prologue(args, wsl, lds, blk, G, tidl); }
    SEAM(0);
    for (int l = 0; l < DEPTH; ++l) {
        const int pb = 1 + PH_PER_LAYER * l;
        const float* gains = args.in[I_GAINS] + (size_t)l * 6 * D;
#pragma unroll
        for (int f = 0; f < 2; ++f) {
            const int p0 = pb + (f ? 10 : 0);
            if (IN(p0)) {
                FRESH(); pg8::Gemm g{(const bf16_t*)(wsl + WS_H), (const bf16_t*)(wsl + WS_WGU) + (size_t)(l * 2 + f) * NGU * D, M, NGU, D};
                pg8::EpiSwiGLU E{(bf16_t*)(wsl + WS_ACT), DFF};
                GemmOrder S; S.init(M, NGU, G, blk); pg8::gemm_phase<pg8::EpiSwiGLU, GemmOrder, true, true>(lds, g, S, E, tidl);
                conv_slot(args, wsl, l + 1, l * 3 + f, (unsigned)G, lds, MISC, tidl);
            }
            SEAM(p0);
            if (IN(p0 + 1)) {
                FRESH(); pg8::Gemm g{(const bf16_t*)(wsl + WS_ACT), (const bf16_t*)(wsl + WS_WD) + (size_t)(l * 2 + f) * D * DFF, M, D, DFF}; GemmOrder S; S.init(M, D, G, blk);
                pg8::EpiBf16P E{(bf16_t*)(wsl + WS_Y), D};
                pg8::gemm_phase<pg8::EpiBf16P, GemmOrder, true, true>(lds, g, S, E, tidl);
            }
            SEAM(p0 + 1);
            if (IN(p0 + 2)) {
                const bool last = (f == 1 && l == DEPTH - 1);
                if (f == 1) { FRESH(); conv_slot(args, wsl, l + 1, 15, 0u, lds, MISC, tidl); }
                FRESH(); bf16_t* X = (bf16_t*)(wsl + WS_X); const bf16_t* Yb = (const bf16_t*)(wsl + WS_Y); bf16_t* Hb = (bf16_t*)(wsl + WS_H);
                const float* gpre = f == 0 ? gains + 2 * D : (last ? gains : args.in[I_GAINS] + (size_t)(l + 1) * 6 * D); const float* gpost = gains + (f ? 5 : 1) * D;
                if (f == 0 && l == 0) thin_phase<true, false>(args.in[I_X], X, Yb, gpost, 0.5f, gpre, Hb, blk, G, tidl);
                else if (last) thin_phase<false, true>(X, args.out, Yb, gpost, 0.5f, gpre, (bf16_t*)nullptr, blk, G, tidl);
                else thin_phase<false, false>(X, X, Yb, gpost, 0.5f, gpre, Hb, blk, G, tidl);
            }
            SEAM(p0 + 2);
            if (f == 1) break;
            if (IN(pb + 3)) {
                FRESH(); pg8::Gemm g{(const bf16_t*)(wsl + WS_H), (const bf16_t*)(wsl + WS_WIN) + (size_t)l * NINP * D, M, NINP, D}; GemmOrder S; S.init(M, NINP, G, blk);
                pg8::EpiBf16P E{(bf16_t*)(wsl + WS_PROJ), NINP};
                pg8::gemm_phase<pg8::EpiBf16P, GemmOrder, true, true>(lds, g, S, E, tidl);
            }
            SEAM(pb + 3);
            if (IN(pb + 4)) { FRESH();
                ssm_local(args, wsl, l, blk, G, tidl, lds);
                for (int u = blk; u < 768; u += G) dn_chunk_prep(args, wsl, l, u, lds, tidl); }
            SEAM(pb + 4);
            if (IN(pb + 5)) {
                FRESH(); const int lane = tidl & 63, wave = __builtin_amdgcn_readfirstlane(tidl >> 6), gw = blk * NWAVES + wave, ngw = G * NWAVES;
                if (blk < 24) { dn_scan_wg2(wsl, blk >> 1, blk & 1, lds, tidl); }
                if (blk >= 24) for (int wu = (blk - 24) * NWAVES + wave; wu < 4096; wu += (G - 24) * NWAVES) ssm_final_unit(args, wsl, l, wu, lds + wave * SSM_WLDS, lane);
                __syncthreads();
                if (blk >= 24) for (int u = blk - 24; u < 1152; u += G - 24) attn_unit_mfma(args, wsl, u, lds, tidl);
                conv_slot(args, wsl, l + 1, l * 3 + 2, (unsigned)G, lds, MISC, tidl);
            }
            SEAM(pb + 5);
            if (IN(pb + 6)) {
                if (blk >= 64) { FRESH(); for (int u = blk - 64; u < 768; u += G - 64) dn_out_unit(wsl, u, tidl); }
                FRESH(); pg8::Gemm g{(const bf16_t*)(wsl + WS_YGB), (const bf16_t*)(wsl + WS_WGLU) + (size_t)l * 512 * 512, M, 512, 512}; GemmOrder S; S.init(M, 512, G, blk);
                pg8::EpiF32 E{(float*)(wsl + WS_Z), 512};
                pg8::gemm_phase<pg8::EpiF32, GemmOrder, true, true>(lds, g, S, E, tidl);
            }
            SEAM(pb + 6);
            if (IN(pb + 7)) { FRESH(); mix_phase(args, wsl, l, blk, G, tidl);
            }
            SEAM(pb + 7);
            if (IN(pb + 8)) {
                FRESH(); pg8::Gemm g{(const bf16_t*)(wsl + WS_MIX), (const bf16_t*)(wsl + WS_WOUT) + (size_t)l * D * D, M, D, D}; GemmOrder S; S.init(M, D, G, blk);
                pg8::EpiBf16P E{(bf16_t*)(wsl + WS_Y), D};
                pg8::gemm_phase<pg8::EpiBf16P, GemmOrder, true, true>(lds, g, S, E, tidl);
            }
            SEAM(pb + 8);
            if (IN(pb + 9)) { FRESH(); bf16_t* X = (bf16_t*)(wsl + WS_X); thin_phase<false, false>(X, X, (const bf16_t*)(wsl + WS_Y), gains + 3 * D, 1.0f, gains + 4 * D, (bf16_t*)(wsl + WS_H), blk, G, tidl); }
            SEAM(pb + 9);
        }
    }
#undef IN
#undef SEAM
}

#ifndef MK_ONE_LAUNCH
#define MK_ONE_LAUNCH 1
#endif
extern "C" void kernel_launch(void* const* d_in, const int* in_sizes, int n_in, void* d_out, int out_size, void* d_ws, size_t ws_size, hipStream_t stream) {
    static int grid = 0;
    if (grid == 0) {
        if (n_in != N_IN || in_sizes[0] != M * D || out_size != M * D || ws_size < WS_END) { fprintf(stderr, "kernel_launch: unexpected shapes (n_in %d, in0 %d, out %d, ws %zu, need %zu)\n", n_in, n_in > 0 ? in_sizes[0] : -1, out_size, ws_size, (size_t)WS_END); grid = -1; return; }
        int dev = 0, cus = 0, per_cu = 0;
        if (hipGetDevice(&dev) != hipSuccess || hipDeviceGetAttribute(&cus, hipDeviceAttributeMultiprocessorCount, dev) != hipSuccess) { grid = -1; return; }
        if (hipFuncSetAttribute((const void*)fwd_kernel, hipFuncAttributeMaxDynamicSharedMemorySize, LDS_BYTES) != hipSuccess) { fprintf(stderr, "kernel_launch: hipFuncSetAttribute failed\n"); grid = -1; return; }
        if (hipOccupancyMaxActiveBlocksPerMultiprocessor(&per_cu, (const void*)fwd_kernel, NTHR, LDS_BYTES) != hipSuccess || per_cu < 1) fprintf(stderr, "kernel_launch: occupancy query reports %d\n", per_cu);
        (void)hipGetLastError();
        if (cus != 256) { fprintf(stderr, "kernel_launch: built for a 256-CU device (got %d)\n", cus); grid = -1; return; }
        grid = cus;
    }
    if (grid < 0) return;
    (void)hipMemsetAsync((char*)d_ws + WS_CTL, 0, CTL_ZERO_BYTES, stream);
    Args a{};
    for (int i = 0; i < N_IN; ++i) a.in[i] = (const float*)d_in[i];
    a.out = (float*)d_out; a.ws = (unsigned char*)d_ws;
#if MK_ONE_LAUNCH
    a.ph_lo = 0; a.ph_hi = NPH;
    hipLaunchKernelGGL(fwd_kernel, dim3(grid), dim3(NTHR), LDS_BYTES, stream, a);
#else
    for (int p = 0; p < NPH; ++p) { a.ph_lo = p; a.ph_hi = p + 1; hipLaunchKernelGGL(fwd_kernel, dim3(grid), dim3(NTHR), LDS_BYTES, stream, a); }
#endif
}
```

Baseline: 6.492 ms.

## Fold prenorm gains into weights and apply row scales in GEMM epilogues

```diff
diff --git a/kernel.hip b/kernel.hip
--- a/kernel.hip
+++ b/kernel.hip
@@ -46,6 +46,21 @@
                     for (int n = 0; n < 2; ++n) *(f32x4*)(rowp + bj * HALF + n * 16) = acc[ai][bj][m][n]; }
     }
 };
+struct EpiBf16PS {
+    static constexpr bool PERM = true, AFTER_DRAIN = false;
+    bf16_t* O; int ldc; const PG8_LAS float* rs; int pm0;
+    __device__ __forceinline__ void operator()(const f32x4 (&acc)[2][2][4][2], const Unit& u, int wr, int wc, int fr, int fq) const {
+        const int row0 = u.pm * BM + wr * 64 + fr, col0 = u.pn * BM + wc * 32 + 8 * fq;
+#pragma unroll
+        for (int ai = 0; ai < 2; ++ai)
+#pragma unroll
+            for (int m = 0; m < 4; ++m) { bf16_t* rowp = O + (size_t)(row0 + ai * HALF + m * 16) * ldc + col0; const float s = rs[row0 - pm0 * BM + ai * HALF + m * 16];
+#pragma unroll
+                for (int bj = 0; bj < 2; ++bj) { const f32x4 v0 = acc[ai][bj][m][0] * s, v1 = acc[ai][bj][m][1] * s;
+                    u32x4 w; w.x = cvt_pk_bf16(v0[0], v0[1]); w.y = cvt_pk_bf16(v0[2], v0[3]); w.z = cvt_pk_bf16(v1[0], v1[1]); w.w = cvt_pk_bf16(v1[2], v1[3]);
+                    *(u32x4*)(rowp + bj * HALF) = w; } asm volatile("" ::: "memory"); }
+    }
+};
 struct EpiBf16P {
     static constexpr bool PERM = true, AFTER_DRAIN = false;
     bf16_t* O; int ldc;
@@ -63,18 +78,18 @@
 };
 struct EpiSwiGLU {
     static constexpr bool PERM = true, AFTER_DRAIN = false;
-    bf16_t* O; int ldc;
+    bf16_t* O; int ldc; const PG8_LAS float* rs; int pm0;
     __device__ __forceinline__ static float silu_mul(float g, float u) { return g * u * __builtin_amdgcn_rcpf(1.0f + __builtin_amdgcn_exp2f(-1.44269504089f * g)); }
     __device__ __forceinline__ void operator()(const f32x4 (&acc)[2][2][4][2], const Unit& u, int wr, int wc, int fr, int fq) const {
         const int row0 = u.pm * BM + wr * 64 + fr, col0 = u.pn * HALF + wc * 32 + 8 * fq;
 #pragma unroll
         for (int ai = 0; ai < 2; ++ai)
 #pragma unroll
-            for (int m = 0; m < 4; ++m) { bf16_t* rowp = O + (size_t)(row0 + ai * HALF + m * 16) * ldc + col0;
-                const f32x4 g0 = acc[ai][0][m][0], g1 = acc[ai][0][m][1], u0 = acc[ai][1][m][0], u1 = acc[ai][1][m][1];
+            for (int m = 0; m < 4; ++m) { bf16_t* rowp = O + (size_t)(row0 + ai * HALF + m * 16) * ldc + col0; const float s = rs[row0 - pm0 * BM + ai * HALF + m * 16];
+                const f32x4 g0 = acc[ai][0][m][0] * s, g1 = acc[ai][0][m][1] * s, u0 = acc[ai][1][m][0] * s, u1 = acc[ai][1][m][1] * s;
                 u32x4 w; w.x = cvt_pk_bf16(silu_mul(g0[0], u0[0]), silu_mul(g0[1], u0[1])); w.y = cvt_pk_bf16(silu_mul(g0[2], u0[2]), silu_mul(g0[3], u0[3]));
                 w.z = cvt_pk_bf16(silu_mul(g1[0], u1[0]), silu_mul(g1[1], u1[1])); w.w = cvt_pk_bf16(silu_mul(g1[2], u1[2]), silu_mul(g1[3], u1[3]));
-                *(u32x4*)rowp = w; }
+                *(u32x4*)rowp = w; asm volatile("" ::: "memory"); }
     }
 };
 
@@ -218,6 +233,7 @@
 constexpr size_t WS_WGLU = WS_WOUT + 32 * MiB;
 constexpr size_t WS_X = WS_WGLU + 2 * MiB;
 constexpr size_t WS_H = WS_X + 64 * MiB;
+constexpr size_t WS_RS = WS_H;
 constexpr size_t WS_ACT = WS_H + 32 * MiB;
 constexpr size_t WS_Y = WS_ACT + 88 * MiB;
 constexpr size_t WS_PROJ = WS_Y + 64 * MiB;
@@ -334,7 +350,7 @@
 __device__ __forceinline__ float siluf_(float x) { return x / (1.0f + expf(-x)); }
 #define LDS_WAIT() asm volatile("s_waitcnt lgkmcnt(0)" ::: "memory")
 
-struct CvItem { const float* src; bf16_t* dst; int ldw, K, nvalid; };
+struct CvItem { const float* src; bf16_t* dst; const float* gk; int ldw, K, nvalid; };
 __device__ __forceinline__ void cv_load(const CvItem& d, f32x4 (&r)[8], int lane) {
     if (d.nvalid == 32) { const int c4 = lane & 7, kr = lane >> 3;
 #pragma unroll
@@ -343,10 +359,10 @@
 __device__ __forceinline__ void cv_finish(const CvItem& d, const f32x4 (&r)[8], LAS float* scr, int lane) {
     if (d.nvalid == 32) { const int c4 = lane & 7, kr = lane >> 3;
 #pragma unroll
-        for (int i = 0; i < 8; ++i) { const int kk = 8 * i + kr; scr[kk * 33 + 4 * c4] = r[i].x; scr[kk * 33 + 4 * c4 + 1] = r[i].y; scr[kk * 33 + 4 * c4 + 2] = r[i].z; scr[kk * 33 + 4 * c4 + 3] = r[i].w; } }
+        for (int i = 0; i < 8; ++i) { const int kk = 8 * i + kr; const float gg = d.gk ? d.gk[kk] : 1.0f; scr[kk * 33 + 4 * c4] = r[i].x * gg; scr[kk * 33 + 4 * c4 + 1] = r[i].y * gg; scr[kk * 33 + 4 * c4 + 2] = r[i].z * gg; scr[kk * 33 + 4 * c4 + 3] = r[i].w * gg; } }
     else { const int c = lane & 31;
 #pragma unroll 8
-        for (int i = 0; i < 32; ++i) { const int kk = 2 * i + (lane >> 5); scr[kk * 33 + c] = (c < d.nvalid) ? d.src[(size_t)kk * d.ldw + c] : 0.f; } }
+        for (int i = 0; i < 32; ++i) { const int kk = 2 * i + (lane >> 5); scr[kk * 33 + c] = (c < d.nvalid) ? d.src[(size_t)kk * d.ldw + c] * (d.gk ? d.gk[kk] : 1.0f) : 0.f; } }
     LDS_WAIT(); asm volatile("" ::: "memory");
     const int c8 = lane & 7;
 #pragma unroll
@@ -355,36 +371,36 @@
         *(u32x4*)(d.dst + (size_t)n * d.K + 8 * c8) = o; }
     LDS_WAIT(); asm volatile("" ::: "memory");
 }
-__device__ __forceinline__ void rmsnorm_row_bf16(const float* xrow, const float* gain, bf16_t* orow, int lane) {
+__device__ __forceinline__ void rowscale_bf16(const float* xrow, bf16_t* orow, float* rs, int lane) {
     f32x4 v[8]; float ss = 0.f;
 #pragma unroll
     for (int j = 0; j < 8; ++j) { v[j] = ((const f32x4*)xrow)[lane + 64 * j]; ss += (v[j].x * v[j].x + v[j].y * v[j].y) + (v[j].z * v[j].z + v[j].w * v[j].w); }
     const float r = rsqrtf(wave_sum(lane, ss) * (1.f / D) + EPS);
 #pragma unroll
-    for (int j = 0; j < 8; ++j) { const f32x4 g = ((const f32x4*)gain)[lane + 64 * j]; u32x2 w; w.x = pk2(v[j].x * r * g.x, v[j].y * r * g.y); w.y = pk2(v[j].z * r * g.z, v[j].w * r * g.w);
-        ((u32x2*)orow)[lane + 64 * j] = w; }
+    for (int j = 0; j < 8; ++j) { u32x2 w; w.x = pk2(v[j].x, v[j].y); w.y = pk2(v[j].z, v[j].w); ((u32x2*)orow)[lane + 64 * j] = w; }
+    if (lane == 0) *rs = r;
 }
 constexpr int CV_GU = 2 * 352 * 32, CV_D = 2 * 64 * 88, CV_IN = 192 * 32, CV_OUT = 64 * 32, CV_GLU = 16 * 8, CV_ITEMS = CV_GU + CV_D + CV_IN + CV_OUT + CV_GLU;
 __device__ __forceinline__ CvItem cv_decode(const Args& a, unsigned char* ws, int L, int it) {
     int r = it; CvItem d;
     if (r < CV_GU) { const int mi = L * 2 + r / (352 * 32), q = r % (352 * 32), kb = q / 352, ng = q % 352, nd0 = 32 * ng, pn = nd0 >> 8, wi = nd0 & 255, bj = wi >> 7, i = wi & 127;
-        d.src = (bj ? a.in[I_WU] : a.in[I_WG]) + (size_t)mi * D * DFF + (size_t)(64 * kb) * DFF + 128 * pn + i; d.ldw = DFF; d.nvalid = 32;
+        d.src = (bj ? a.in[I_WU] : a.in[I_WG]) + (size_t)mi * D * DFF + (size_t)(64 * kb) * DFF + 128 * pn + i; d.ldw = DFF; d.nvalid = 32; d.gk = a.in[I_GAINS] + (size_t)(L * 6 + ((mi & 1) ? 4 : 0)) * D + 64 * kb;
         d.dst = (bf16_t*)(ws + WS_WGU) + (size_t)mi * NGU * D + (size_t)nd0 * D + 64 * kb; d.K = D; return d; }
     r -= CV_GU;
     if (r < CV_D) { const int mi = L * 2 + r / (64 * 88), q = r % (64 * 88), kb = q / 64, ng = q % 64;
-        d.src = a.in[I_WD] + (size_t)mi * DFF * D + (size_t)(64 * kb) * D + 32 * ng; d.ldw = D; d.nvalid = 32;
+        d.src = a.in[I_WD] + (size_t)mi * DFF * D + (size_t)(64 * kb) * D + 32 * ng; d.ldw = D; d.nvalid = 32; d.gk = nullptr;
         d.dst = (bf16_t*)(ws + WS_WD) + (size_t)mi * D * DFF + (size_t)(32 * ng) * DFF + 64 * kb; d.K = DFF; return d; }
     r -= CV_D;
     if (r < CV_IN) { const int kb = r / 192, ng = r % 192; int nv = NIN - 32 * ng; nv = nv > 32 ? 32 : (nv < 0 ? 0 : nv);
-        d.src = a.in[I_WIN] + (size_t)L * D * NIN + (size_t)(64 * kb) * NIN + 32 * ng; d.ldw = NIN; d.nvalid = nv;
+        d.src = a.in[I_WIN] + (size_t)L * D * NIN + (size_t)(64 * kb) * NIN + 32 * ng; d.ldw = NIN; d.nvalid = nv; d.gk = a.in[I_GAINS] + (size_t)(L * 6 + 2) * D + 64 * kb;
         d.dst = (bf16_t*)(ws + WS_WIN) + (size_t)L * NINP * D + (size_t)(32 * ng) * D + 64 * kb; d.K = D; return d; }
     r -= CV_IN;
     if (r < CV_OUT) { const int kb = r / 64, ng = r % 64;
-        d.src = a.in[I_WOUT] + (size_t)L * D * D + (size_t)(64 * kb) * D + 32 * ng; d.ldw = D; d.nvalid = 32;
+        d.src = a.in[I_WOUT] + (size_t)L * D * D + (size_t)(64 * kb) * D + 32 * ng; d.ldw = D; d.nvalid = 32; d.gk = nullptr;
         d.dst = (bf16_t*)(ws + WS_WOUT) + (size_t)L * D * D + (size_t)(32 * ng) * D + 64 * kb; d.K = D; return d; }
     r -= CV_OUT;
     { const int kb = r / 16, ng = r % 16;
-        d.src = a.in[I_GLUW] + (size_t)L * 512 * 512 + (size_t)(64 * kb) * 512 + 32 * ng; d.ldw = 512; d.nvalid = 32;
+        d.src = a.in[I_GLUW] + (size_t)L * 512 * 512 + (size_t)(64 * kb) * 512 + 32 * ng; d.ldw = 512; d.nvalid = 32; d.gk = nullptr;
         d.dst = (bf16_t*)(ws + WS_WGLU) + (size_t)L * 512 * 512 + (size_t)(32 * ng) * 512 + 64 * kb; d.K = 512; return d; }
 }
 __device__ __forceinline__ void cv_run(const Args& a, unsigned char* ws, int L, int first, int stride, int count, LAS float* scr, int lane) {
@@ -406,7 +422,7 @@
     const int lane = tid & 63, wave = __builtin_amdgcn_readfirstlane(tid >> 6), gw = blk * NWAVES + wave, ngw = G * NWAVES;
     LAS float* scr = (LAS float*)(lds + wave * 16384);
     cv_run(a, ws, 0, gw, ngw, (CV_ITEMS + ngw - 1) / ngw, scr, lane);
-    for (int m = gw; m < M; m += ngw) rmsnorm_row_bf16(a.in[I_X] + (size_t)m * D, a.in[I_GAINS], (bf16_t*)(ws + WS_H) + (size_t)m * D, lane);
+    for (int m = gw; m < M; m += ngw) rowscale_bf16(a.in[I_X] + (size_t)m * D, (bf16_t*)(ws + WS_X) + (size_t)m * D, (float*)(ws + WS_RS) + m, lane);
 }
 constexpr int CW_Q = 8192, CW_DONE = 8192 + 64 * 8;
 __device__ __forceinline__ void conv_slot(const Args& a, unsigned char* ws, int L, int slot, unsigned target, LAS unsigned char* lds, volatile LAS unsigned* MISC, int tid) {
@@ -431,7 +447,7 @@
 
 __device__ __forceinline__ void bf8_to_f32(const u32x4 w, float (&o)[8]) { o[0] = bf_lo(w.x); o[1] = bf_hi(w.x); o[2] = bf_lo(w.y); o[3] = bf_hi(w.y); o[4] = bf_lo(w.z); o[5] = bf_hi(w.z); o[6] = bf_lo(w.w); o[7] = bf_hi(w.w); }
 template <bool SRC_F32, bool DST_F32>
-__device__ __forceinline__ void thin_phase(const void* xsrc, void* xdst, const bf16_t* y, const float* gpost, float scale, const float* gpre, bf16_t* h, int blk, int G, int tid) {
+__device__ __forceinline__ void thin_phase(const void* xsrc, void* xdst, const bf16_t* y, const float* gpost, float scale, float* rs, int blk, int G, int tid) {
     const int lane = tid & 63, wave = __builtin_amdgcn_readfirstlane(tid >> 6), gw = blk * NWAVES + wave, ngw = G * NWAVES;
     for (int m = gw; m < M; m += ngw) {
         float yv[4][8], xv[4][8]; float ss = 0.f;
@@ -449,11 +465,7 @@
             for (int i = 0; i < 8; ++i) { xv[j][i] += yv[j][i] * r1 * gg[i]; s2 += xv[j][i] * xv[j][i]; }
             if (DST_F32) { ((f32x4*)((float*)xdst + (size_t)m * D))[(lane + 64 * j) * 2] = (f32x4){xv[j][0], xv[j][1], xv[j][2], xv[j][3]}; ((f32x4*)((float*)xdst + (size_t)m * D))[(lane + 64 * j) * 2 + 1] = (f32x4){xv[j][4], xv[j][5], xv[j][6], xv[j][7]}; }
             else { u32x4 w; w.x = pk2(xv[j][0], xv[j][1]); w.y = pk2(xv[j][2], xv[j][3]); w.z = pk2(xv[j][4], xv[j][5]); w.w = pk2(xv[j][6], xv[j][7]); ((u32x4*)((bf16_t*)xdst + (size_t)m * D))[lane + 64 * j] = w; } }
-        if (h) { const float r2 = rsqrtf(wave_sum(lane, s2) * (1.f / D) + EPS);
-#pragma unroll
-            for (int j = 0; j < 4; ++j) { const f32x4 g0 = ((const f32x4*)gpre)[(lane + 64 * j) * 2], g1 = ((const f32x4*)gpre)[(lane + 64 * j) * 2 + 1];
-                u32x4 w; w.x = pk2(xv[j][0] * r2 * g0.x, xv[j][1] * r2 * g0.y); w.y = pk2(xv[j][2] * r2 * g0.z, xv[j][3] * r2 * g0.w); w.z = pk2(xv[j][4] * r2 * g1.x, xv[j][5] * r2 * g1.y); w.w = pk2(xv[j][6] * r2 * g1.z, xv[j][7] * r2 * g1.w);
-                ((u32x4*)(h + (size_t)m * D))[lane + 64 * j] = w; } }
+        if (rs) { const float r2 = rsqrtf(wave_sum(lane, s2) * (1.f / D) + EPS); if (lane == 0) rs[m] = r2; }
     }
 }
 
@@ -625,6 +637,13 @@
     }
 }
 
+constexpr int RS_LDS_OFF = 131072;
+template <class Sched> __device__ __forceinline__ int load_row_scales(const Sched& S, const float* RS, LAS unsigned char* lds, int tid) {
+    pg8::Unit u; (void)S.next(0, u);
+    const int pm0 = (u.pm >> 3) << 3; ((LAS f32x4*)(lds + RS_LDS_OFF))[tid] = ((const f32x4*)(RS + (size_t)pm0 * 256))[tid];
+    __syncthreads();
+    return pm0;
+}
 typedef pg8::StaticOrder GemmOrder;
 typedef short bf16x8 __attribute__((ext_vector_type(8)));
 __device__ __forceinline__ int kperm(int k) { return (k & ~31) + 8 * ((k & 15) >> 2) + 4 * ((k >> 4) & 1) + (k & 3); }
@@ -912,8 +931,9 @@
     __syncthreads();
     XcdBarrier bar; bar.bar = (unsigned*)(ws + WS_CTL) + CW_BAR; bar.x = 0; bar.st = nullptr;
     if (hi - lo > 1) bar = xcd_barrier_post((unsigned*)(ws + WS_CTL) + CW_BAR, MISC + 8);
+#define PSITE(S_, k_) do {} while (0)
 #define IN(k) (lo <= (k) && (k) < hi)
-#define FRESH() int tidl = tid; unsigned wz_ = 0; asm volatile("" : "+v"(tidl), "+s"(wz_)); unsigned char* wsl = ws + wz_
+#define FRESH() int tidl = tid; unsigned wz_ = 0; int blkl = blk; asm volatile("" : "+v"(tidl), "+s"(wz_), "+s"(blkl)); unsigned char* wsl = ws + wz_
 #define SEAM(k) do { if (IN(k) && IN((k) + 1)) xcd_barrier(bar); } while (0)
 
     if (IN(0)) { FRESH(); p0_prologue(args, wsl, lds, blk, G, tidl); }
@@ -925,14 +945,15 @@
         for (int f = 0; f < 2; ++f) {
             const int p0 = pb + (f ? 10 : 0);
             if (IN(p0)) {
-                FRESH(); pg8::Gemm g{(const bf16_t*)(wsl + WS_H), (const bf16_t*)(wsl + WS_WGU) + (size_t)(l * 2 + f) * NGU * D, M, NGU, D};
-                pg8::EpiSwiGLU E{(bf16_t*)(wsl + WS_ACT), DFF};
-                GemmOrder S; S.init(M, NGU, G, blk); pg8::gemm_phase<pg8::EpiSwiGLU, GemmOrder, true, true>(lds, g, S, E, tidl);
+                FRESH(); pg8::Gemm g{(const bf16_t*)(wsl + WS_X), (const bf16_t*)(wsl + WS_WGU) + (size_t)(l * 2 + f) * NGU * D, M, NGU, D};
+                GemmOrder S; S.init(M, NGU, G, blkl); PSITE(S, 1); const int pm0 = load_row_scales(S, (const float*)(wsl + WS_RS), lds, tidl);
+                pg8::EpiSwiGLU E{(bf16_t*)(wsl + WS_ACT), DFF, (const LAS float*)(lds + RS_LDS_OFF), pm0};
+                pg8::gemm_phase<pg8::EpiSwiGLU, GemmOrder, true, true>(lds, g, S, E, tidl);
                 conv_slot(args, wsl, l + 1, l * 3 + f, (unsigned)G, lds, MISC, tidl);
             }
             SEAM(p0);
             if (IN(p0 + 1)) {
-                FRESH(); pg8::Gemm g{(const bf16_t*)(wsl + WS_ACT), (const bf16_t*)(wsl + WS_WD) + (size_t)(l * 2 + f) * D * DFF, M, D, DFF}; GemmOrder S; S.init(M, D, G, blk);
+                FRESH(); pg8::Gemm g{(const bf16_t*)(wsl + WS_ACT), (const bf16_t*)(wsl + WS_WD) + (size_t)(l * 2 + f) * D * DFF, M, D, DFF}; GemmOrder S; S.init(M, D, G, blkl); PSITE(S, 2);
                 pg8::EpiBf16P E{(bf16_t*)(wsl + WS_Y), D};
                 pg8::gemm_phase<pg8::EpiBf16P, GemmOrder, true, true>(lds, g, S, E, tidl);
             }
@@ -940,18 +961,18 @@
             if (IN(p0 + 2)) {
                 const bool last = (f == 1 && l == DEPTH - 1);
                 if (f == 1) { FRESH(); conv_slot(args, wsl, l + 1, 15, 0u, lds, MISC, tidl); }
-                FRESH(); bf16_t* X = (bf16_t*)(wsl + WS_X); const bf16_t* Yb = (const bf16_t*)(wsl + WS_Y); bf16_t* Hb = (bf16_t*)(wsl + WS_H);
-                const float* gpre = f == 0 ? gains + 2 * D : (last ? gains : args.in[I_GAINS] + (size_t)(l + 1) * 6 * D); const float* gpost = gains + (f ? 5 : 1) * D;
-                if (f == 0 && l == 0) thin_phase<true, false>(args.in[I_X], X, Yb, gpost, 0.5f, gpre, Hb, blk, G, tidl);
-                else if (last) thin_phase<false, true>(X, args.out, Yb, gpost, 0.5f, gpre, (bf16_t*)nullptr, blk, G, tidl);
-                else thin_phase<false, false>(X, X, Yb, gpost, 0.5f, gpre, Hb, blk, G, tidl);
+                FRESH(); bf16_t* X = (bf16_t*)(wsl + WS_X); const bf16_t* Yb = (const bf16_t*)(wsl + WS_Y); float* RS = (float*)(wsl + WS_RS);
+                const float* gpost = gains + (f ? 5 : 1) * D;
+                if (f == 0 && l == 0) thin_phase<true, false>(args.in[I_X], X, Yb, gpost, 0.5f, RS, blk, G, tidl);
+                else if (last) thin_phase<false, true>(X, args.out, Yb, gpost, 0.5f, (float*)nullptr, blk, G, tidl);
+                else thin_phase<false, false>(X, X, Yb, gpost, 0.5f, RS, blk, G, tidl);
             }
             SEAM(p0 + 2);
             if (f == 1) break;
             if (IN(pb + 3)) {
-                FRESH(); pg8::Gemm g{(const bf16_t*)(wsl + WS_H), (const bf16_t*)(wsl + WS_WIN) + (size_t)l * NINP * D, M, NINP, D}; GemmOrder S; S.init(M, NINP, G, blk);
-                pg8::EpiBf16P E{(bf16_t*)(wsl + WS_PROJ), NINP};
-                pg8::gemm_phase<pg8::EpiBf16P, GemmOrder, true, true>(lds, g, S, E, tidl);
+                FRESH(); pg8::Gemm g{(const bf16_t*)(wsl + WS_X), (const bf16_t*)(wsl + WS_WIN) + (size_t)l * NINP * D, M, NINP, D}; GemmOrder S; S.init(M, NINP, G, blkl); PSITE(S, 3); const int pm0 = load_row_scales(S, (const float*)(wsl + WS_RS), lds, tidl);
+                pg8::EpiBf16PS E{(bf16_t*)(wsl + WS_PROJ), NINP, (const LAS float*)(lds + RS_LDS_OFF), pm0};
+                pg8::gemm_phase<pg8::EpiBf16PS, GemmOrder, true, true>(lds, g, S, E, tidl);
             }
             SEAM(pb + 3);
             if (IN(pb + 4)) { FRESH();
@@ -969,7 +990,7 @@
             SEAM(pb + 5);
             if (IN(pb + 6)) {
                 if (blk >= 64) { FRESH(); for (int u = blk - 64; u < 768; u += G - 64) dn_out_unit(wsl, u, tidl); }
-                FRESH(); pg8::Gemm g{(const bf16_t*)(wsl + WS_YGB), (const bf16_t*)(wsl + WS_WGLU) + (size_t)l * 512 * 512, M, 512, 512}; GemmOrder S; S.init(M, 512, G, blk);
+                FRESH(); pg8::Gemm g{(const bf16_t*)(wsl + WS_YGB), (const bf16_t*)(wsl + WS_WGLU) + (size_t)l * 512 * 512, M, 512, 512}; GemmOrder S; S.init(M, 512, G, blkl); PSITE(S, 4);
                 pg8::EpiF32 E{(float*)(wsl + WS_Z), 512};
                 pg8::gemm_phase<pg8::EpiF32, GemmOrder, true, true>(lds, g, S, E, tidl);
             }
@@ -978,12 +999,12 @@
             }
             SEAM(pb + 7);
             if (IN(pb + 8)) {
-                FRESH(); pg8::Gemm g{(const bf16_t*)(wsl + WS_MIX), (const bf16_t*)(wsl + WS_WOUT) + (size_t)l * D * D, M, D, D}; GemmOrder S; S.init(M, D, G, blk);
+                FRESH(); pg8::Gemm g{(const bf16_t*)(wsl + WS_MIX), (const bf16_t*)(wsl + WS_WOUT) + (size_t)l * D * D, M, D, D}; GemmOrder S; S.init(M, D, G, blkl); PSITE(S, 5);
                 pg8::EpiBf16P E{(bf16_t*)(wsl + WS_Y), D};
                 pg8::gemm_phase<pg8::EpiBf16P, GemmOrder, true, true>(lds, g, S, E, tidl);
             }
             SEAM(pb + 8);
-            if (IN(pb + 9)) { FRESH(); bf16_t* X = (bf16_t*)(wsl + WS_X); thin_phase<false, false>(X, X, (const bf16_t*)(wsl + WS_Y), gains + 3 * D, 1.0f, gains + 4 * D, (bf16_t*)(wsl + WS_H), blk, G, tidl); }
+            if (IN(pb + 9)) { FRESH(); bf16_t* X = (bf16_t*)(wsl + WS_X); thin_phase<false, false>(X, X, (const bf16_t*)(wsl + WS_Y), gains + 3 * D, 1.0f, (float*)(wsl + WS_RS), blk, G, tidl); }
             SEAM(pb + 9);
         }
     }
```

Result: no change. 6.451 ms (-0.6%).
